# Kernel optimization log

Measured on AMD Instinct MI355X. Metric: run time of the kernel, lower is better.

The kernel has to match this reference:

```python
"""Interleaved hybrid decoder trunk: 4 residual layers alternating two causal token mixers.

Layer i uses mixer (i mod 2): even layers run an S5-style complex-diagonal state-space
mixer, odd layers run MoBA-style block-sparse attention with learned block choice.
Each layer is: h <- h + OutProj( Mixer(InProj(RMSNorm(h))) * SiLU(gate) ), where the
single combined input projection yields the mixer's inputs and a SiLU gate path.

Input  x: (BATCH, SEQ, D_MODEL) float32
Output  : (BATCH, SEQ, D_MODEL) float32
"""
import jax, jax.numpy as jnp
from jax import lax
import numpy as np

D_MODEL = 1024
BATCH = 1
SEQ = 16384
DEPTH = 4

N_MIXERS = 2
N_SSM_LAYERS = (DEPTH + 1) // 2
N_ATTN_LAYERS = DEPTH // 2
SSM_WIDTH = D_MODEL
SSM_GROUP = 16
SSM_GROUPS = SSM_WIDTH // SSM_GROUP
SSM_STATE = 64
DT_MIN = 1e-3
DT_MAX = 1e-1
HEAD_DIM = 128
N_HEADS = D_MODEL // HEAD_DIM
ATTN_WIDTH = N_HEADS * HEAD_DIM
ROT_DIM = HEAD_DIM // 4
ROPE_THETA = 500000.0
MOBA_BLOCK = 256
MOBA_TOPK = 3
Q_CHUNK = 128
NORM_EPS = 1e-6


def rms_norm(x, g):
    xf = x.astype(jnp.float32)
    y = xf * lax.rsqrt(jnp.mean(xf * xf, axis=-1, keepdims=True) + NORM_EPS)
    return (y * g.astype(jnp.float32)).astype(x.dtype)


def partial_rotary(x, pos):
    half = ROT_DIM // 2
    inv_freq = ROPE_THETA ** (-(jnp.arange(half, dtype=jnp.float32) * 2.0) / ROT_DIM)
    ang = pos.astype(jnp.float32)[:, None] * inv_freq[None, :]
    cos, sin = jnp.cos(ang), jnp.sin(ang)
    xf = x.astype(jnp.float32)
    x1, x2, rest = xf[..., :half], xf[..., half:ROT_DIM], xf[..., ROT_DIM:]
    out = jnp.concatenate([x1 * cos - x2 * sin, x2 * cos + x1 * sin, rest], axis=-1)
    return out.astype(x.dtype)


def _complex_linear_combine(e1, e2):
    a1r, a1i, b1r, b1i = e1
    a2r, a2i, b2r, b2i = e2
    ar = a2r * a1r - a2i * a1i
    ai = a2r * a1i + a2i * a1r
    br = a2r * b1r - a2i * b1i + b2r
    bi = a2r * b1i + a2i * b1r + b2i
    return (ar, ai, br, bi)


def s5_mixer(h, w_in, a_re, a_im, log_dt, b_re, b_im, c_re, c_im, d_skip, w_glu, b_glu, w_out):
    bsz, seq, _ = h.shape
    proj = h @ w_in
    u, z = proj[..., :SSM_WIDTH], proj[..., SSM_WIDTH:]
    uf = u.astype(jnp.float32)
    ug = uf.reshape(bsz, seq, SSM_GROUPS, SSM_GROUP)
    dt = jnp.exp(log_dt.astype(jnp.float32))[:, None]
    lr, li = a_re.astype(jnp.float32), a_im.astype(jnp.float32)
    mag = jnp.exp(lr * dt)
    ab_re, ab_im = mag * jnp.cos(li * dt), mag * jnp.sin(li * dt)
    den = lr * lr + li * li
    nr, ni = ab_re - 1.0, ab_im
    f_re = (nr * lr + ni * li) / den
    f_im = (ni * lr - nr * li) / den
    bu_re = jnp.einsum('blgc,gpc->blgp', ug, b_re.astype(jnp.float32))
    bu_im = jnp.einsum('blgc,gpc->blgp', ug, b_im.astype(jnp.float32))
    in_re = f_re * bu_re - f_im * bu_im
    in_im = f_re * bu_im + f_im * bu_re
    a_re_t = jnp.broadcast_to(ab_re, in_re.shape)
    a_im_t = jnp.broadcast_to(ab_im, in_re.shape)
    _, _, s_re, s_im = lax.associative_scan(
        _complex_linear_combine, (a_re_t, a_im_t, in_re, in_im), axis=1)
    y = (jnp.einsum('blgp,gcp->blgc', s_re, c_re.astype(jnp.float32))
         - jnp.einsum('blgp,gcp->blgc', s_im, c_im.astype(jnp.float32)))
    y = y.reshape(bsz, seq, SSM_WIDTH) + d_skip.astype(jnp.float32) * uf
    y = jax.nn.gelu(y)
    y = y * jax.nn.sigmoid(y @ w_glu.astype(jnp.float32) + b_glu.astype(jnp.float32))
    y = y.astype(h.dtype) * jax.nn.silu(z)
    return y @ w_out


def moba_mixer(h, w_in, q_gain, k_gain, w_out):
    bsz, seq, _ = h.shape
    proj = h @ w_in
    q, k, v, z = jnp.split(proj, 4, axis=-1)

    def heads(t):
        return t.reshape(bsz, seq, N_HEADS, HEAD_DIM).transpose(0, 2, 1, 3)

    pos = jnp.arange(seq)
    q = partial_rotary(rms_norm(heads(q), q_gain), pos)
    k = partial_rotary(rms_norm(heads(k), k_gain), pos)
    v = heads(v)
    n_blocks = -(-seq // MOBA_BLOCK)
    pad = n_blocks * MOBA_BLOCK - seq
    k_pad = jnp.pad(k, ((0, 0), (0, 0), (0, pad), (0, 0)))
    v_pad = jnp.pad(v, ((0, 0), (0, 0), (0, pad), (0, 0)))
    k_blocks = k_pad.reshape(bsz, N_HEADS, n_blocks, MOBA_BLOCK, HEAD_DIM)
    v_blocks = v_pad.reshape(bsz, N_HEADS, n_blocks, MOBA_BLOCK, HEAD_DIM)
    k_mean = jnp.mean(k_blocks.astype(jnp.float32), axis=3)
    top_k = min(MOBA_TOPK, n_blocks)
    scale = HEAD_DIM ** -0.5
    b_idx = jnp.arange(bsz)[:, None, None, None]
    h_idx = jnp.arange(N_HEADS)[None, :, None, None]
    blk_ids = jnp.arange(n_blocks)
    key_off = jnp.arange(MOBA_BLOCK)

    def chunk(c):
        start = c * Q_CHUNK
        qc = lax.dynamic_slice_in_dim(q, start, Q_CHUNK, axis=2).astype(jnp.float32)
        own = start // MOBA_BLOCK
        q_pos = start + jnp.arange(Q_CHUNK)
        gate = jnp.einsum('bhqd,bhnd->bhqn', qc, k_mean)
        gate = jnp.where(blk_ids[None, None, None, :] < own, gate, -jnp.inf)
        _, sel = lax.top_k(gate, top_k)
        sel_valid = sel < own
        k_sel = k_blocks[b_idx, h_idx, sel].astype(jnp.float32)
        v_sel = v_blocks[b_idx, h_idx, sel].astype(jnp.float32)
        s_sel = jnp.einsum('bhqd,bhqnkd->bhqnk', qc, k_sel) * scale
        s_sel = jnp.where(sel_valid[..., None], s_sel, -jnp.inf)
        k_own = lax.dynamic_slice_in_dim(k_pad, own * MOBA_BLOCK, MOBA_BLOCK, axis=2).astype(jnp.float32)
        v_own = lax.dynamic_slice_in_dim(v_pad, own * MOBA_BLOCK, MOBA_BLOCK, axis=2).astype(jnp.float32)
        s_own = jnp.einsum('bhqd,bhkd->bhqk', qc, k_own) * scale
        causal = (own * MOBA_BLOCK + key_off)[None, :] <= q_pos[:, None]
        s_own = jnp.where(causal, s_own, -jnp.inf)
        logits = jnp.concatenate(
            [s_own, s_sel.reshape(bsz, N_HEADS, Q_CHUNK, top_k * MOBA_BLOCK)], axis=-1)
        p = jax.nn.softmax(logits, axis=-1)
        p_own = p[..., :MOBA_BLOCK]
        p_sel = p[..., MOBA_BLOCK:].reshape(bsz, N_HEADS, Q_CHUNK, top_k, MOBA_BLOCK)
        o = (jnp.einsum('bhqk,bhkd->bhqd', p_own, v_own)
             + jnp.einsum('bhqnk,bhqnkd->bhqd', p_sel, v_sel))
        return o.astype(h.dtype)

    out = lax.map(chunk, jnp.arange(seq // Q_CHUNK))
    out = out.transpose(1, 0, 3, 2, 4).reshape(bsz, seq, ATTN_WIDTH)
    return (out * jax.nn.silu(z)) @ w_out


def setup_inputs(seed: int = 0) -> dict:
    key = jax.random.key(seed)
    ks = jax.random.split(key, 20)
    f32 = jnp.float32
    na, nb = N_SSM_LAYERS, N_ATTN_LAYERS
    G, P, C = SSM_GROUPS, SSM_STATE, SSM_GROUP
    x = jax.random.normal(ks[0], (BATCH, SEQ, D_MODEL), f32)
    norm_g = 1.0 + 0.02 * jax.random.normal(ks[1], (DEPTH, D_MODEL), f32)
    ssm_w_in = jax.random.normal(ks[2], (na, D_MODEL, 2 * SSM_WIDTH), f32) * D_MODEL ** -0.5
    ssm_a_re = -0.5 + 0.01 * jax.random.normal(ks[3], (na, G, P), f32)
    ssm_a_im = (jnp.pi * jnp.arange(P, dtype=f32))[None, None, :] + 0.01 * jax.random.normal(ks[4], (na, G, P), f32)
    ssm_log_dt = jax.random.uniform(ks[5], (na, G), f32, minval=float(np.log(DT_MIN)), maxval=float(np.log(DT_MAX)))
    ssm_b_re = jax.random.normal(ks[6], (na, G, P, C), f32) * (2 * C) ** -0.5
    ssm_b_im = jax.random.normal(ks[7], (na, G, P, C), f32) * (2 * C) ** -0.5
    ssm_c_re = jax.random.normal(ks[8], (na, G, C, P), f32) * P ** -0.5
    ssm_c_im = jax.random.normal(ks[9], (na, G, C, P), f32) * P ** -0.5
    ssm_d = jax.random.normal(ks[10], (na, SSM_WIDTH), f32)
    ssm_w_glu = jax.random.normal(ks[11], (na, SSM_WIDTH, SSM_WIDTH), f32) * SSM_WIDTH ** -0.5
    ssm_b_glu = 0.01 * jax.random.normal(ks[12], (na, SSM_WIDTH), f32)
    ssm_w_out = jax.random.normal(ks[13], (na, SSM_WIDTH, D_MODEL), f32) * SSM_WIDTH ** -0.5
    attn_w_in = jax.random.normal(ks[14], (nb, D_MODEL, 4 * ATTN_WIDTH), f32) * D_MODEL ** -0.5
    attn_q_gain = 1.0 + 0.02 * jax.random.normal(ks[15], (nb, HEAD_DIM), f32)
    attn_k_gain = 1.0 + 0.02 * jax.random.normal(ks[16], (nb, HEAD_DIM), f32)
    attn_w_out = jax.random.normal(ks[17], (nb, ATTN_WIDTH, D_MODEL), f32) * ATTN_WIDTH ** -0.5
    return {"x": x, "norm_g": norm_g, "ssm_w_in": ssm_w_in, "ssm_a_re": ssm_a_re,
            "ssm_a_im": ssm_a_im, "ssm_log_dt": ssm_log_dt, "ssm_b_re": ssm_b_re,
            "ssm_b_im": ssm_b_im, "ssm_c_re": ssm_c_re, "ssm_c_im": ssm_c_im,
            "ssm_d": ssm_d, "ssm_w_glu": ssm_w_glu, "ssm_b_glu": ssm_b_glu,
            "ssm_w_out": ssm_w_out, "attn_w_in": attn_w_in, "attn_q_gain": attn_q_gain,
            "attn_k_gain": attn_k_gain, "attn_w_out": attn_w_out}


def reference(x, norm_g, ssm_w_in, ssm_a_re, ssm_a_im, ssm_log_dt, ssm_b_re, ssm_b_im,
              ssm_c_re, ssm_c_im, ssm_d, ssm_w_glu, ssm_b_glu, ssm_w_out,
              attn_w_in, attn_q_gain, attn_k_gain, attn_w_out):
    h = x
    for i in range(DEPTH):
        hn = rms_norm(h, norm_g[i])
        j = i // N_MIXERS
        if i % N_MIXERS == 0:
            y = s5_mixer(hn, ssm_w_in[j], ssm_a_re[j], ssm_a_im[j], ssm_log_dt[j],
                         ssm_b_re[j], ssm_b_im[j], ssm_c_re[j], ssm_c_im[j], ssm_d[j],
                         ssm_w_glu[j], ssm_b_glu[j], ssm_w_out[j])
        else:
            y = moba_mixer(hn, attn_w_in[j], attn_q_gain[j], attn_k_gain[j], attn_w_out[j])
        h = h + y
    return h
```

## Files before the change

kernel.hip:

```cpp
#include <hip/hip_runtime.h>
#include <hip/hip_cooperative_groups.h>
#include <cstdio>
#include <cstdint>
namespace cg = cooperative_groups;

#define LAS __attribute__((address_space(3)))
typedef unsigned short bf16_t;
typedef short bf16x8 __attribute__((ext_vector_type(8)));
typedef short s16x4 __attribute__((ext_vector_type(4)));
typedef float f32x2 __attribute__((ext_vector_type(2)));
typedef float f32x4 __attribute__((ext_vector_type(4)));
typedef float f32x16 __attribute__((ext_vector_type(16)));
typedef unsigned u32x2 __attribute__((ext_vector_type(2)));
typedef unsigned u32x4 __attribute__((ext_vector_type(4)));
typedef __bf16 bf16v2 __attribute__((ext_vector_type(2)));

__device__ __forceinline__ unsigned pk2(float lo, float hi) { f32x2 v = {lo, hi}; bf16v2 b = __builtin_convertvector(v, bf16v2); return __builtin_bit_cast(unsigned, b); }
__device__ __forceinline__ float bflo(unsigned w) { return __uint_as_float(w << 16); }
__device__ __forceinline__ float bfhi(unsigned w) { return __uint_as_float(w & 0xffff0000u); }
__device__ __forceinline__ float sigmoidf_(float x) { return 1.0f / (1.0f + __expf(-x)); }
__device__ __forceinline__ float gelu_tanh(float y) { const float t = 0.7978845608028654f * (y + 0.044715f * y * y * y); const float e = __expf(2.0f * t); const float th = 1.0f - 2.0f / (e + 1.0f); return 0.5f * y * (1.0f + th); }

__device__ __forceinline__ int tid_l() { int t = threadIdx.x; asm volatile("" : "+v"(t)); return t; }
__device__ __forceinline__ int sg_l(int v) { v = __builtin_amdgcn_readfirstlane(v); asm volatile("" : "+s"(v)); return v; }
constexpr int L = 16384, DM = 1024, NH = 8, HD = 128, NBLK = 64;
constexpr size_t MiB = 1u << 20;
constexpr size_t WS_CTL = 0, WS_BAR = 16 * 1024, WS_KMEAN = 256 * 1024, WS_ROWSQ = 512 * 1024;
constexpr int LDS_BARST = 146432;
constexpr size_t WS_W = 1 * MiB, WS_TAB = 11 * MiB, WS_XN = 21 * MiB, WS_BIG = 53 * MiB;
constexpr size_t WS_U = WS_BIG, WS_Z = WS_BIG + 32 * MiB, WS_YG = WS_BIG + 64 * MiB, WS_Y2 = WS_BIG + 96 * MiB;
constexpr size_t WS_P1 = 181 * MiB, WS_P2 = 213 * MiB, WS_SLOC = 181 * MiB, WS_SIN = 213 * MiB;
constexpr size_t WS_LPART = 245 * MiB, WS_ROPE = 247 * MiB, WS_EP = 249 * MiB, WS_END = 251 * MiB;
constexpr int EP_STRIDE = 19 * 64 * 2;
constexpr int TAB_STRIDE = 147456;
constexpr int LIST_PER_HEAD = 516096;
__host__ __device__ __forceinline__ int list_off(int n) { return 16128 * n - 128 * n * (n - 1); }
constexpr int LDS_BYTES = 147456;
constexpr float NORM_EPS = 1e-6f;

namespace pg8 {
constexpr int BM = 256, BK = 64, HALF = 128, HTB = HALF * BK * 2, STAGE_BYTES = 8 * HTB, NXCD = 8, WGM = 8;
__host__ __device__ __forceinline__ int lds_byte(int r, int c) { const int st = (r >> 4) * 2 + (c >> 5), rr = r & 15, cc = c & 31, ob = rr * 64 + cc * 2; return st * 1024 + (ob ^ (((ob >> 9) & 1) << 5)); }
__host__ __device__ __forceinline__ void stage_rc(int b, int& R, int& C) { const int st = b / 1024, sb = b % 1024, swz = sb ^ (((sb >> 9) & 1) << 5); R = (st >> 1) * 16 + swz / 64; C = (st & 1) * 32 + (swz % 64) / 2; }
__host__ __device__ __forceinline__ int perm32(int rho) { const int n = rho >> 4, i = rho & 15; return 8 * (i >> 2) + 4 * n + (i & 3); }
struct Unit { int pm, pn; };
struct Gemm { const bf16_t* A; const bf16_t* Bt; int M, N, K; };
struct StaticOrder {
    int nM, nN, nwg, G, c;
    __host__ __device__ void init(int M, int N, int G_, int c_) { nM = M / BM; nN = N / BM; nwg = nM * nN; G = G_; c = c_; }
    __host__ __device__ bool next(int i, Unit& u) const {
        const long Lx = (long)i * G + c; if (Lx >= nwg) return false;
        int wgid = (int)Lx; { const int q = nwg / NXCD, r = nwg % NXCD, xcd = wgid % NXCD, off = wgid / NXCD; wgid = (xcd < r ? xcd * (q + 1) : r * (q + 1) + (xcd - r) * q) + off; }
        const int nig = WGM * nN, gid = wgid / nig, fm = gid * WGM, gsz = (nM - fm) < WGM ? (nM - fm) : WGM;
        u.pm = fm + ((wgid % nig) % gsz); u.pn = (wgid % nig) / gsz; return true;
    }
    __device__ __forceinline__ void a_ready(const Unit&) const {}
    __device__ __forceinline__ void done(const Unit&) const {}
};

struct EpiStore {
    static constexpr bool PERM = true, AFTER_DRAIN = false;
    bf16_t* O; int ldc; int split_cols; size_t split_stride; const float* rowsq;
    __device__ __forceinline__ void operator()(const f32x4 (&acc)[2][2][4][2], const Unit& u, int wr, int wc, int fr, int fq) const {
        const int row0 = u.pm * BM + wr * 64 + fr; int colt = u.pn * BM; bf16_t* base = O;
        if (split_cols) { const int t = colt / split_cols; base += (size_t)t * split_stride; colt -= t * split_cols; }
        const int col0 = colt + wc * 32 + 8 * fq;
#pragma unroll
        for (int ai = 0; ai < 2; ++ai)
#pragma unroll
            for (int m = 0; m < 4; ++m) { bf16_t* rowp = base + (size_t)(row0 + ai * HALF + m * 16) * ldc + col0;
                const float rs = rsqrtf(rowsq[row0 + ai * HALF + m * 16] * (1.f / 1024.f) + NORM_EPS);
#pragma unroll
                for (int bj = 0; bj < 2; ++bj) { const f32x4 v0 = acc[ai][bj][m][0] * rs, v1 = acc[ai][bj][m][1] * rs;
                    u32x4 w; w.x = pk2(v0[0], v0[1]); w.y = pk2(v0[2], v0[3]); w.z = pk2(v1[0], v1[1]); w.w = pk2(v1[2], v1[3]);
                    *(u32x4*)(rowp + bj * HALF) = w; } }
    }
};
struct EpiGlu {
    static constexpr bool PERM = true, AFTER_DRAIN = false;
    const bf16_t* YG; const bf16_t* Z; const float* bias; bf16_t* O;
    __device__ __forceinline__ void operator()(const f32x4 (&acc)[2][2][4][2], const Unit& u, int wr, int wc, int fr, int fq) const {
        const int row0 = u.pm * BM + wr * 64 + fr; const int col0 = u.pn * BM + wc * 32 + 8 * fq;
#pragma unroll
        for (int bj = 0; bj < 2; ++bj) {
            const f32x4 b0 = *(const f32x4*)(bias + col0 + bj * HALF), b1 = *(const f32x4*)(bias + col0 + bj * HALF + 4);
#pragma unroll
            for (int ai = 0; ai < 2; ++ai)
#pragma unroll
                for (int m = 0; m < 4; ++m) {
                    const size_t off = (size_t)(row0 + ai * HALF + m * 16) * DM + col0 + bj * HALF;
                    const u32x4 yv = *(const u32x4*)(YG + off), zv = *(const u32x4*)(Z + off);
                    const f32x4 v0 = acc[ai][bj][m][0] + b0, v1 = acc[ai][bj][m][1] + b1;
                    float r[8];
#pragma unroll
                    for (int q = 0; q < 4; ++q) {
                        const float a0 = q < 2 ? v0[2 * q] : v1[2 * q - 4], a1 = q < 2 ? v0[2 * q + 1] : v1[2 * q - 3];
                        const float y0 = bflo(yv[q]), y1 = bfhi(yv[q]), z0 = bflo(zv[q]), z1 = bfhi(zv[q]);
                        r[2 * q] = y0 * sigmoidf_(a0) * (z0 * sigmoidf_(z0)); r[2 * q + 1] = y1 * sigmoidf_(a1) * (z1 * sigmoidf_(z1));
                    }
                    u32x4 w; w.x = pk2(r[0], r[1]); w.y = pk2(r[2], r[3]); w.z = pk2(r[4], r[5]); w.w = pk2(r[6], r[7]);
                    *(u32x4*)(O + off) = w;
                }
        }
    }
};
struct EpiRes {
    static constexpr bool PERM = true, AFTER_DRAIN = false;
    const float* base; float* out; bf16_t* xn; float* rowsq;
    __device__ __forceinline__ void operator()(const f32x4 (&acc)[2][2][4][2], const Unit& u, int wr, int wc, int fr, int fq) const {
        const int row0 = u.pm * BM + wr * 64 + fr; const int col0 = u.pn * BM + wc * 32 + 8 * fq;
#pragma unroll
        for (int ai = 0; ai < 2; ++ai)
#pragma unroll
            for (int m = 0; m < 4; ++m) {
                float ss = 0.f;
#pragma unroll
                for (int bj = 0; bj < 2; ++bj) {
                    const size_t off = (size_t)(row0 + ai * HALF + m * 16) * DM + col0 + bj * HALF;
                    const f32x4 v0 = *(const f32x4*)(base + off) + acc[ai][bj][m][0], v1 = *(const f32x4*)(base + off + 4) + acc[ai][bj][m][1];
                    *(f32x4*)(out + off) = v0; *(f32x4*)(out + off + 4) = v1;
                    if (xn) {
                        u32x4 w; w.x = pk2(v0[0], v0[1]); w.y = pk2(v0[2], v0[3]); w.z = pk2(v1[0], v1[1]); w.w = pk2(v1[2], v1[3]);
                        *(u32x4*)(xn + off) = w;
                        ss += (v0[0] * v0[0] + v0[1] * v0[1]) + (v0[2] * v0[2] + v0[3] * v0[3]) + (v1[0] * v1[0] + v1[1] * v1[1]) + (v1[2] * v1[2] + v1[3] * v1[3]);
                    }
                }
                if (xn) { ss += __shfl_xor(ss, 16); ss += __shfl_xor(ss, 32); if (fq == 0) atomicAdd(rowsq + row0 + ai * HALF + m * 16, ss); }
            }
    }
};

template <class Epi, class Sched, bool ALIGN_EPI = false, bool SP2 = false>
__device__ __forceinline__ void gemm_phase(LAS unsigned char* lds, const Gemm g, const Sched& S, const Epi& E) {
    const int tid = tid_l(), wid = __builtin_amdgcn_readfirstlane(tid >> 6), lane = tid & 63, wr = wid >> 2, wc = wid & 3, fr = lane & 15, fq = lane >> 4;
    const int K = g.K, nt = K / BK;
    unsigned voffA[2], voffB[2];
#pragma unroll
    for (int i = 0; i < 2; ++i) { int R, C; stage_rc(tid * 16 + i * 8192, R, C); const int Rb = Epi::PERM ? ((R & ~31) + perm32(R & 31)) : R;
        voffA[i] = (unsigned)(R * K + C) * 2u; voffB[i] = (unsigned)(Rb * K + C) * 2u; }
    const size_t kstep = (size_t)(BK * 2);
    const size_t hstep = (size_t)HALF * K * 2;
    const size_t tstep = 2 * hstep;
    const unsigned ldsw = (unsigned)wid * 1024u;
    const int aoff = lds_byte(wr * 64 + fr, fq * 8), boff = lds_byte(wc * 32 + fr, fq * 8);
#define PG8_SA(b, h) (((b) * 2 + (h)) * HTB)
#define PG8_SB(b, h) ((4 + (b) * 2 + (h)) * HTB)
#define PG8_STAGE(bufoff, gbase, voff) do { _Pragma("unroll") for (int _i = 0; _i < 2; ++_i) \
        __builtin_amdgcn_global_load_lds((const unsigned*)((const char*)(gbase) + (voff)[_i]), (LAS unsigned*)(lds + (bufoff) + ldsw + _i * 8192), 16, 0, 0); } while (0)
#define PG8_LDA(dst, b, h) do { _Pragma("unroll") for (int m = 0; m < 4; ++m) _Pragma("unroll") for (int k = 0; k < 2; ++k) dst[m][k] = *(const LAS bf16x8*)(lds + PG8_SA(b, h) + aoff + m * 2048 + k * 1024); } while (0)
#define PG8_LDB(dst, b, h) do { _Pragma("unroll") for (int n = 0; n < 2; ++n) _Pragma("unroll") for (int k = 0; k < 2; ++k) dst[n][k] = *(const LAS bf16x8*)(lds + PG8_SB(b, h) + boff + n * 2048 + k * 1024); } while (0)
#define PG8_MMA(ai, bj, At, Bt) do { __builtin_amdgcn_s_setprio(1); _Pragma("unroll") for (int m = 0; m < 4; ++m) _Pragma("unroll") for (int n = 0; n < 2; ++n) _Pragma("unroll") for (int k = 0; k < 2; ++k) \
        acc[ai][bj][m][n] = __builtin_amdgcn_mfma_f32_16x16x32_bf16(Bt[n][k], At[m][k], acc[ai][bj][m][n], 0, 0, 0); __builtin_amdgcn_s_setprio(0); } while (0)
#define PG8_WAIT_V(n) asm volatile("s_waitcnt vmcnt(" #n ")" ::: "memory")
#define PG8_WAIT_L(n) asm volatile("s_waitcnt lgkmcnt(" #n ")" ::: "memory")
#define PG8_BAR __builtin_amdgcn_s_barrier()
#define PG8_SCHED __builtin_amdgcn_sched_barrier(0)
    Unit cur, nxt; int ui = 0;
    if (!S.next(0, cur)) return;
    f32x4 acc[2][2][4][2];
#pragma unroll
    for (int a = 0; a < 2; ++a)
#pragma unroll
        for (int b = 0; b < 2; ++b)
#pragma unroll
            for (int m = 0; m < 4; ++m)
#pragma unroll
                for (int n = 0; n < 2; ++n) acc[a][b][m][n] = (f32x4){0.f, 0.f, 0.f, 0.f};
    bf16x8 At[4][2], B0[2][2], B1[2][2];
    const char* cA = (const char*)g.A + (size_t)cur.pm * tstep; const char* cB = (const char*)g.Bt + (size_t)cur.pn * tstep;
    S.a_ready(cur);
    if constexpr (SP2) {
        PG8_STAGE(PG8_SB(0, 0), cB, voffB); PG8_STAGE(PG8_SB(0, 1), cB + hstep, voffB); PG8_STAGE(PG8_SA(0, 0), cA, voffA); PG8_STAGE(PG8_SA(0, 1), cA + hstep, voffA);
        if (wr == 1) PG8_BAR;
        PG8_WAIT_V(2); PG8_BAR;
        PG8_STAGE(PG8_SB(1, 0), cB + kstep, voffB); PG8_STAGE(PG8_SA(1, 0), cA + kstep, voffA); PG8_STAGE(PG8_SB(1, 1), cB + hstep + kstep, voffB);
        PG8_WAIT_V(6); PG8_BAR;
    } else {
        PG8_STAGE(PG8_SB(0, 0), cB, voffB); PG8_STAGE(PG8_SA(0, 0), cA, voffA); PG8_STAGE(PG8_SB(0, 1), cB + hstep, voffB); PG8_STAGE(PG8_SA(0, 1), cA + hstep, voffA);
        if (wr == 1) PG8_BAR;
        PG8_WAIT_V(4); PG8_BAR;
        PG8_STAGE(PG8_SB(1, 0), cB + kstep, voffB); PG8_STAGE(PG8_SA(1, 0), cA + kstep, voffA); PG8_STAGE(PG8_SB(1, 1), cB + hstep + kstep, voffB);
        PG8_WAIT_V(6); PG8_BAR;
    }
    for (;;) {
        const bool has_next = S.next(ui + 1, nxt);
        const char* nA = has_next ? (const char*)g.A + (size_t)nxt.pm * tstep : cA; const char* nB = has_next ? (const char*)g.Bt + (size_t)nxt.pn * tstep : cB;
        for (int t = 0; t < nt; t += 2) {
            const bool last = (t == nt - 2);
            const char* a1 = cA + (size_t)(t + 1) * kstep;
            const char* a2 = last ? nA : cA + (size_t)(t + 2) * kstep; const char* b2 = last ? nB : cB + (size_t)(t + 2) * kstep;
            const char* a3 = a2 + kstep; const char* b3 = b2 + kstep;
            if (last && has_next) S.a_ready(nxt);
            if constexpr (SP2) {
            PG8_LDB(B0, 0, 0); PG8_LDB(B1, 0, 1); PG8_SCHED; PG8_LDA(At, 0, 0); PG8_STAGE(PG8_SA(1, 1), a1 + hstep, voffA);
            PG8_WAIT_V(8); PG8_WAIT_L(0); PG8_BAR; PG8_MMA(0, 0, At, B0); PG8_MMA(0, 1, At, B1); PG8_BAR; PG8_SCHED;
            PG8_LDA(At, 0, 1); PG8_STAGE(PG8_SB(0, 0), b2, voffB); PG8_STAGE(PG8_SB(0, 1), b2 + hstep, voffB); PG8_STAGE(PG8_SA(0, 0), a2, voffA);
            PG8_WAIT_V(8); PG8_WAIT_L(0); PG8_BAR; PG8_MMA(1, 0, At, B0); PG8_MMA(1, 1, At, B1); PG8_BAR; PG8_SCHED;
            PG8_LDB(B0, 1, 0); PG8_LDB(B1, 1, 1); PG8_SCHED; PG8_LDA(At, 1, 0); PG8_STAGE(PG8_SA(0, 1), a2 + hstep, voffA);
            PG8_WAIT_V(8); PG8_WAIT_L(0); PG8_BAR; PG8_MMA(0, 0, At, B0); PG8_MMA(0, 1, At, B1); PG8_BAR; PG8_SCHED;
            PG8_LDA(At, 1, 1); PG8_STAGE(PG8_SB(1, 0), b3, voffB); PG8_STAGE(PG8_SB(1, 1), b3 + hstep, voffB); PG8_STAGE(PG8_SA(1, 0), a3, voffA);
            PG8_WAIT_V(8); PG8_WAIT_L(0); PG8_BAR; PG8_MMA(1, 0, At, B0); PG8_MMA(1, 1, At, B1); PG8_BAR; PG8_SCHED;
            } else {
            PG8_LDB(B0, 0, 0); PG8_SCHED; PG8_LDA(At, 0, 0); PG8_STAGE(PG8_SA(1, 1), a1 + hstep, voffA);
            PG8_WAIT_L(8); PG8_BAR; PG8_WAIT_L(0); PG8_MMA(0, 0, At, B0); PG8_BAR; PG8_SCHED;
            PG8_LDB(B1, 0, 1); PG8_STAGE(PG8_SB(0, 0), b2, voffB);
            PG8_BAR; PG8_WAIT_L(0); PG8_MMA(0, 1, At, B1); PG8_BAR;
            PG8_LDA(At, 0, 1); PG8_STAGE(PG8_SA(0, 0), a2, voffA);
            PG8_BAR; PG8_WAIT_L(0); PG8_MMA(1, 0, At, B0); PG8_BAR; PG8_SCHED;
            PG8_STAGE(PG8_SB(0, 1), b2 + hstep, voffB);
            PG8_WAIT_V(6); PG8_BAR; PG8_MMA(1, 1, At, B1); PG8_BAR;
            PG8_LDB(B0, 1, 0); PG8_SCHED; PG8_LDA(At, 1, 0); PG8_STAGE(PG8_SA(0, 1), a2 + hstep, voffA);
            PG8_WAIT_L(8); PG8_BAR; PG8_WAIT_L(0); PG8_MMA(0, 0, At, B0); PG8_BAR; PG8_SCHED;
            PG8_LDB(B1, 1, 1); PG8_STAGE(PG8_SB(1, 0), b3, voffB);
            PG8_BAR; PG8_WAIT_L(0); PG8_MMA(0, 1, At, B1); PG8_BAR;
            PG8_LDA(At, 1, 1); PG8_STAGE(PG8_SA(1, 0), a3, voffA);
            PG8_BAR; PG8_WAIT_L(0); PG8_MMA(1, 0, At, B0); PG8_BAR; PG8_SCHED;
            PG8_STAGE(PG8_SB(1, 1), b3 + hstep, voffB);
            PG8_WAIT_V(6); PG8_BAR; PG8_MMA(1, 1, At, B1); PG8_BAR;
            }
        }
        if constexpr (ALIGN_EPI) { if (wr == 0) PG8_BAR; }
        if constexpr (!Epi::AFTER_DRAIN) { E(acc, cur, wr, wc, fr, fq); S.done(cur); }
        if (!has_next) break;
#pragma unroll
        for (int a = 0; a < 2; ++a)
#pragma unroll
            for (int b = 0; b < 2; ++b)
#pragma unroll
                for (int m = 0; m < 4; ++m)
#pragma unroll
                    for (int n = 0; n < 2; ++n) acc[a][b][m][n] = (f32x4){0.f, 0.f, 0.f, 0.f};
        cur = nxt; cA = nA; cB = nB; ++ui;
        if constexpr (ALIGN_EPI) { if (wr == 1) PG8_BAR; }
    }
    PG8_WAIT_V(0);
    if constexpr (!ALIGN_EPI) { if (wr == 0) PG8_BAR; }
    PG8_BAR;
#undef PG8_SA
#undef PG8_SB
#undef PG8_STAGE
#undef PG8_LDA
#undef PG8_LDB
#undef PG8_MMA
#undef PG8_WAIT_V
#undef PG8_WAIT_L
#undef PG8_BAR
#undef PG8_SCHED
}
}

struct Args { const float* in[18]; float* out; unsigned char* ws; };
typedef const __attribute__((address_space(4))) Args* ArgsP;
__device__ __forceinline__ ArgsP launder(ArgsP p) { asm volatile("" : "+s"(p)); return p; }

#define MFMA16(a, b, c) __builtin_amdgcn_mfma_f32_16x16x32_bf16((a), (b), (c), 0, 0, 0)
#define MFMA32(a, b, c) __builtin_amdgcn_mfma_f32_32x32x16_bf16((a), (b), (c), 0, 0, 0)

__device__ __forceinline__ float wave_sum(float v) {
#pragma unroll
    for (int o = 1; o < 64; o <<= 1) v += __shfl_xor(v, o);
    return v;
}

__device__ __forceinline__ int head_perm(int x) { const int pos = x & 127; return (x & ~127) + (pos & 3) * 32 + (pos >> 2); }
template <int MODE, bool GAIN>
__device__ __forceinline__ void transpose_item(const float* W, int K, int N, bf16_t* WT, float* scr, int item, int lane, const float* gain = nullptr) {
    const int nblk = N / 32, kb = item / nblk, nb = item % nblk, k0 = 64 * kb, n0 = 32 * nb;
#pragma unroll 8
    for (int i = 0; i < 32; ++i) { const int kk = 2 * i + (lane >> 5); int sk = k0 + kk, sn = n0 + (lane & 31);
        if (MODE == 1 && sn >= 3072) sn = head_perm(sn);
        if (MODE == 2) sk = head_perm(sk);
        scr[kk * 33 + (lane & 31)] = W[(size_t)sk * N + sn] * (GAIN ? gain[sk] : 1.f); }
    __builtin_amdgcn_wave_barrier(); asm volatile("s_waitcnt lgkmcnt(0)" ::: "memory");
    const int c = lane & 7;
#pragma unroll
    for (int j = 0; j < 4; ++j) { const int n = (lane >> 3) + 8 * j; const float* s = scr + (8 * c) * 33 + n;
        u32x4 o; o.x = pk2(s[0 * 33], s[1 * 33]); o.y = pk2(s[2 * 33], s[3 * 33]); o.z = pk2(s[4 * 33], s[5 * 33]); o.w = pk2(s[6 * 33], s[7 * 33]);
        *(u32x4*)(WT + (size_t)(n0 + n) * K + k0 + 8 * c) = o; }
    asm volatile("s_waitcnt lgkmcnt(0)" ::: "memory"); __builtin_amdgcn_wave_barrier();
}

__device__ __forceinline__ void ssm_tables(ArgsP a, int j, int g, unsigned char* smem, unsigned char* tab) {
    float* Epow = (float*)smem;
    float* Bb = Epow + 17 * 64 * 2;
    float* Cc = Bb + 64 * 16 * 2;
    float* Fp = Cc + 16 * 64 * 2;
    float* Km = Fp + 128;
    const int tid = tid_l();
    const float* a_re = a->in[3] + (size_t)(j * 64 + g) * 64; const float* a_im = a->in[4] + (size_t)(j * 64 + g) * 64;
    const float* b_re = a->in[6] + (size_t)(j * 64 + g) * 64 * 16; const float* b_im = a->in[7] + (size_t)(j * 64 + g) * 64 * 16;
    const float* c_re = a->in[8] + (size_t)(j * 64 + g) * 16 * 64; const float* c_im = a->in[9] + (size_t)(j * 64 + g) * 16 * 64;
    { const float* ep = (const float*)(a->ws + WS_EP) + (size_t)(j * 64 + g) * EP_STRIDE;
      for (int e = tid; e < 17 * 64 * 2; e += 512) Epow[e] = ep[e];
      if (tid < 128) Fp[tid] = ep[18 * 128 + tid]; }
    __syncthreads();
    for (int e = tid; e < 1024; e += 512) {
        { const int p = e >> 4; const float fr_ = Fp[p * 2], fi_ = Fp[p * 2 + 1], br = b_re[e], bi = b_im[e];
          Bb[e * 2] = fr_ * br - fi_ * bi; Bb[e * 2 + 1] = fr_ * bi + fi_ * br; }
        Cc[e * 2] = c_re[e]; Cc[e * 2 + 1] = c_im[e];
    }
    __syncthreads();
    for (int e = tid; e < 4096; e += 512) {
        const int d = e >> 8, c = (e >> 4) & 15, c2 = e & 15; float acc = 0.f;
        for (int p = 0; p < 64; ++p) {
            const float ar = Epow[(d * 64 + p) * 2], ai = Epow[(d * 64 + p) * 2 + 1], br = Bb[(p * 16 + c2) * 2], bi = Bb[(p * 16 + c2) * 2 + 1];
            const float gr = ar * br - ai * bi, gi = ar * bi + ai * br;
            acc += Cc[(c * 64 + p) * 2] * gr - Cc[(c * 64 + p) * 2 + 1] * gi;
        }
        Km[e] = acc;
    }
    __syncthreads();
    for (int e = tid; e < 16 * 64; e += 512) {
        const int d = e >> 6, l = e & 63, c = l & 15, ts = l >> 5, c0 = ((l >> 4) & 1) * 8, dd = d - ts; float v[8];
#pragma unroll
        for (int jj = 0; jj < 8; ++jj) v[jj] = dd >= 0 ? Km[(dd * 16 + c) * 16 + c0 + jj] : 0.f;
        u32x4 w; w.x = pk2(v[0], v[1]); w.y = pk2(v[2], v[3]); w.z = pk2(v[4], v[5]); w.w = pk2(v[6], v[7]);
        *(u32x4*)(tab + d * 1024 + l * 16) = w;
    }
    for (int e = tid; e < 64 * 64; e += 512) {
        const int f = e >> 6, l = e & 63, mt = f >> 3, ks = f & 7, m = mt * 16 + (l & 15), p = m >> 1, ri = m & 1, tau = ks * 2 + (l >> 5), c0 = ((l >> 4) & 1) * 8;
        const float ar = Epow[((15 - tau) * 64 + p) * 2], ai = Epow[((15 - tau) * 64 + p) * 2 + 1]; float v[8];
#pragma unroll
        for (int jj = 0; jj < 8; ++jj) { const float br = Bb[(p * 16 + c0 + jj) * 2], bi = Bb[(p * 16 + c0 + jj) * 2 + 1]; v[jj] = ri == 0 ? (ar * br - ai * bi) : (ar * bi + ai * br); }
        u32x4 w; w.x = pk2(v[0], v[1]); w.y = pk2(v[2], v[3]); w.z = pk2(v[4], v[5]); w.w = pk2(v[6], v[7]);
        *(u32x4*)(tab + 16384 + f * 1024 + l * 16) = w;
    }
    for (int e = tid; e < 64 * 64; e += 512) {
        const int f = e >> 6, l = e & 63, t = f >> 2, kk = f & 3, c = l & 15, m0 = kk * 32 + (l >> 4) * 8; float v[8];
#pragma unroll
        for (int jj = 0; jj < 8; ++jj) { const int m = m0 + jj, p = m >> 1, ri = m & 1;
            const float ar = Epow[((t + 1) * 64 + p) * 2], ai = Epow[((t + 1) * 64 + p) * 2 + 1], cr = Cc[(c * 64 + p) * 2], ci = Cc[(c * 64 + p) * 2 + 1];
            v[jj] = ri == 0 ? (cr * ar - ci * ai) : -(cr * ai + ci * ar); }
        u32x4 w; w.x = pk2(v[0], v[1]); w.y = pk2(v[2], v[3]); w.z = pk2(v[4], v[5]); w.w = pk2(v[6], v[7]);
        *(u32x4*)(tab + 16384 + 65536 + f * 1024 + l * 16) = w;
    }
    __syncthreads();
}

__device__ __forceinline__ void pre0_phase(ArgsP a) {
    const int tid = tid_l(), G = sg_l(gridDim.x), bid = sg_l(blockIdx.x);
    unsigned char* ws = a->ws;
    float* rope = (float*)(ws + WS_ROPE);
    for (int e = bid * 512 + tid; e < L * 16; e += G * 512) {
        const int pos = e >> 4, i = e & 15;
        const double invf = exp(-(double)i * (1.0 / 16.0) * 13.122363377404328);
        double ang = (double)pos * invf; ang -= 6.283185307179586476925 * floor(ang / 6.283185307179586476925);
        rope[e * 2] = (float)cos(ang); rope[e * 2 + 1] = (float)sin(ang);
    }
    float* epb = (float*)(ws + WS_EP);
    for (int e = bid * 512 + tid; e < 2 * 64 * 19 * 64; e += G * 512) {
        const int p = e & 63, n = (e >> 6) % 19, jg = (e >> 6) / 19;
        const double dt = exp((double)a->in[5][jg]);
        const double lr = (double)a->in[3][(size_t)jg * 64 + p], li = (double)a->in[4][(size_t)jg * 64 + p];
        const double pw = n <= 16 ? (double)n : (n == 17 ? 512.0 : 1.0);
        const double mag = exp(lr * dt * pw); double ang = li * dt * pw; ang -= 6.283185307179586476925 * floor(ang / 6.283185307179586476925);
        double cr = cos(ang) * mag, ci = sin(ang) * mag;
        if (n == 18) { const double nr = cr - 1.0, ni = ci, den = lr * lr + li * li; cr = (nr * lr + ni * li) / den; ci = (ni * lr - nr * li) / den; }
        epb[(size_t)jg * EP_STRIDE + (n * 64 + p) * 2] = (float)cr; epb[(size_t)jg * EP_STRIDE + (n * 64 + p) * 2 + 1] = (float)ci;
    }
}
__device__ __forceinline__ void prep_phase(ArgsP a, int layer, const float* h, unsigned char* smem) {
    const int tid = tid_l(), lane = tid & 63, wave = tid >> 6, G = sg_l(gridDim.x), bid = sg_l(blockIdx.x);
    unsigned char* ws = a->ws;
    const int j = layer >> 1;
    if ((layer & 1) == 0) {
        for (int g = bid; g < 64; g += G) ssm_tables(a, j, g, smem, ws + WS_TAB + (size_t)g * TAB_STRIDE);
    }
    __syncthreads();
    float* scr = (float*)(smem + wave * 16384);
    const int gw = bid * 8 + wave, NGW = G * 8;
    bf16_t* Wb = (bf16_t*)(ws + WS_W);
    const float* gain = a->in[1] + layer * 1024;
    if ((layer & 1) == 0) {
        const float* w_in = a->in[2] + (size_t)j * 1024 * 2048; const float* w_glu = a->in[11] + (size_t)j * 1024 * 1024; const float* w_out = a->in[13] + (size_t)j * 1024 * 1024;
        for (int it = gw; it < 2048; it += NGW) {
            if (it < 1024) transpose_item<0, true>(w_in, 1024, 2048, Wb, scr, it, lane, gain);
            else if (it < 1536) transpose_item<0, false>(w_glu, 1024, 1024, Wb + 2048 * 1024, scr, it - 1024, lane);
            else transpose_item<0, false>(w_out, 1024, 1024, Wb + 3072 * 1024, scr, it - 1536, lane);
        }
    } else {
        const float* w_in = a->in[14] + (size_t)j * 1024 * 4096; const float* w_out = a->in[17] + (size_t)j * 1024 * 1024;
        for (int it = gw; it < 2560; it += NGW) {
            if (it < 2048) transpose_item<1, true>(w_in, 1024, 4096, Wb, scr, it, lane, gain);
            else transpose_item<2, false>(w_out, 1024, 1024, Wb + 4096 * 1024, scr, it - 2048, lane);
        }
    }
    if (layer == 0) {
        bf16_t* XN = (bf16_t*)(ws + WS_XN); float* rowsq = (float*)(ws + WS_ROWSQ);
        for (int m = gw; m < L; m += NGW) {
            const f32x4* xr = (const f32x4*)(h + (size_t)m * DM) + lane;
            f32x4 v[4]; float s = 0.f;
#pragma unroll
            for (int q = 0; q < 4; ++q) { v[q] = xr[64 * q]; s += (v[q].x * v[q].x + v[q].y * v[q].y) + (v[q].z * v[q].z + v[q].w * v[q].w); }
            s = wave_sum(s);
            if (lane == 0) rowsq[m] = s;
            u32x2* o8 = (u32x2*)(XN + (size_t)m * DM) + lane;
#pragma unroll
            for (int q = 0; q < 4; ++q) { u32x2 w; w.x = pk2(v[q].x, v[q].y); w.y = pk2(v[q].z, v[q].w); o8[64 * q] = w; }
        }
    }
}

__device__ __forceinline__ void ssm_s1(ArgsP a, unsigned char* smem) {
    const int tid = tid_l(), lane = tid & 63, wave = tid >> 6, G = sg_l(gridDim.x);
    unsigned char* ws = a->ws;
    const bf16_t* U = (const bf16_t*)(ws + WS_U); float* SL = (float*)(ws + WS_SLOC);
    { float* rowsq = (float*)(ws + WS_ROWSQ); for (int e = sg_l(blockIdx.x) * 512 + tid; e < L; e += G * 512) rowsq[e] = 0.f; }
    for (int unit = sg_l(blockIdx.x); unit < 256; unit += G) {
        const int g = unit >> 2, qtr = unit & 3;
        __syncthreads();
        { const u32x4* src = (const u32x4*)(ws + WS_TAB + (size_t)g * TAB_STRIDE + 16384); u32x4* dst = (u32x4*)smem;
          for (int e = tid; e < 4096; e += 512) dst[e] = src[e]; }
        __syncthreads();
#pragma unroll 1
        for (int nt = 0; nt < 2; ++nt) {
            const int chunk0 = qtr * 256 + wave * 32 + nt * 16, n = lane & 15;
            bf16x8 B[8];
#pragma unroll
            for (int ks = 0; ks < 8; ++ks) B[ks] = *(const bf16x8*)(U + (size_t)((chunk0 + n) * 16 + ks * 2 + (lane >> 5)) * DM + g * 16 + ((lane >> 4) & 1) * 8);
#pragma unroll
            for (int mt = 0; mt < 8; ++mt) {
                f32x4 acc = {0.f, 0.f, 0.f, 0.f};
#pragma unroll
                for (int ks = 0; ks < 8; ++ks) { const bf16x8 A = *(const bf16x8*)(smem + (mt * 8 + ks) * 1024 + lane * 16); acc = MFMA16(A, B[ks], acc); }
                *(f32x4*)(SL + ((size_t)(chunk0 + n) * 64 + g) * 128 + mt * 16 + (lane >> 4) * 4) = acc;
                asm volatile("" ::: "memory");
            }
        }
    }
}
__device__ __forceinline__ void ssm_s2(ArgsP a, int j, unsigned char* smem) {
    const int tid = tid_l(), G = sg_l(gridDim.x);
    unsigned char* ws = a->ws;
    const float* SL = (const float*)(ws + WS_SLOC); unsigned* SIN = (unsigned*)(ws + WS_SIN);
    float* ex = (float*)smem;
    for (int unit = sg_l(blockIdx.x); unit < 256; unit += G) {
        const int seg = tid >> 4, sl = tid & 15, st = unit * 16 + sl, g = st >> 6, p = st & 63;
        const float* ep = (const float*)(ws + WS_EP) + (size_t)(j * 64 + g) * EP_STRIDE;
        const float e16r = ep[(16 * 64 + p) * 2], e16i = ep[(16 * 64 + p) * 2 + 1], eSr = ep[(17 * 64 + p) * 2], eSi = ep[(17 * 64 + p) * 2 + 1];
        const float* src = SL + ((size_t)(seg * 32) * 64 + g) * 128 + 2 * p;
        f32x2 v[32];
#pragma unroll
        for (int i = 0; i < 32; ++i) v[i] = *(const f32x2*)(src + (size_t)i * 8192);
        float sr = 0.f, si = 0.f;
#pragma unroll
        for (int i = 0; i < 32; ++i) { const float nr = e16r * sr - e16i * si + v[i].x, ni = e16r * si + e16i * sr + v[i].y; sr = nr; si = ni; }
        __syncthreads();
        ex[(seg * 16 + sl) * 2] = sr; ex[(seg * 16 + sl) * 2 + 1] = si;
        __syncthreads();
        float cr = 0.f, ci = 0.f;
        for (int s = 0; s < seg; ++s) { const float xr = ex[(s * 16 + sl) * 2], xi = ex[(s * 16 + sl) * 2 + 1]; const float nr = eSr * cr - eSi * ci + xr, ni = eSr * ci + eSi * cr + xi; cr = nr; ci = ni; }
        unsigned* dst = SIN + ((size_t)(seg * 32) * 64 + g) * 64 + p;
#pragma unroll
        for (int i = 0; i < 32; ++i) {
            dst[(size_t)i * 4096] = pk2(cr, ci);
            const float nr = e16r * cr - e16i * ci + v[i].x, ni = e16r * ci + e16i * cr + v[i].y; cr = nr; ci = ni;
        }
    }
}
__device__ __forceinline__ void ssm_s3(ArgsP a, int j, unsigned char* smem) {
    const int tid = tid_l(), lane = tid & 63, wave = tid >> 6, G = sg_l(gridDim.x);
    unsigned char* ws = a->ws;
    const bf16_t* U = (const bf16_t*)(ws + WS_U); const bf16_t* SIN = (const bf16_t*)(ws + WS_SIN); bf16_t* YG = (bf16_t*)(ws + WS_YG);
    const float* dsk = a->in[10] + j * 1024;
    for (int unit = sg_l(blockIdx.x); unit < 256; unit += G) {
        const int g = unit >> 2, qtr = unit & 3;
        __syncthreads();
        { const u32x4* srcF = (const u32x4*)(ws + WS_TAB + (size_t)g * TAB_STRIDE); u32x4* dst = (u32x4*)smem;
          for (int e = tid; e < 1024; e += 512) dst[e] = srcF[e];
          const u32x4* srcC = (const u32x4*)(ws + WS_TAB + (size_t)g * TAB_STRIDE + 16384 + 65536);
          for (int e = tid; e < 4096; e += 512) dst[1024 + e] = srcC[e]; }
        __syncthreads();
        const unsigned char* Fl = smem; const unsigned char* Wl = smem + 16384;
        const int n = lane & 15, cq = (lane >> 4) * 4;
        const f32x4 dv = *(const f32x4*)(dsk + g * 16 + cq);
#pragma unroll 1
        for (int nt = 0; nt < 2; ++nt) {
            const int chunk = qtr * 256 + wave * 32 + nt * 16 + n;
            bf16x8 Bu[8], Bs[4];
#pragma unroll
            for (int ks = 0; ks < 8; ++ks) Bu[ks] = *(const bf16x8*)(U + (size_t)(chunk * 16 + ks * 2 + (lane >> 5)) * DM + g * 16 + ((lane >> 4) & 1) * 8);
#pragma unroll
            for (int kk = 0; kk < 4; ++kk) Bs[kk] = *(const bf16x8*)(SIN + ((size_t)chunk * 64 + g) * 128 + kk * 32 + (lane >> 4) * 8);
#pragma unroll
            for (int t = 0; t < 16; ++t) {
                f32x4 acc = {0.f, 0.f, 0.f, 0.f};
#pragma unroll
                for (int i = 0; i <= t / 2; ++i) { const bf16x8 A = *(const bf16x8*)(Fl + (t - 2 * i) * 1024 + lane * 16); acc = MFMA16(A, Bu[i], acc); }
#pragma unroll
                for (int kk = 0; kk < 4; ++kk) { const bf16x8 A = *(const bf16x8*)(Wl + (t * 4 + kk) * 1024 + lane * 16); acc = MFMA16(A, Bs[kk], acc); }
                const size_t off = (size_t)(chunk * 16 + t) * DM + g * 16 + cq;
                const u32x2 uv = *(const u32x2*)(U + off);
                const float y0 = gelu_tanh(acc[0] + dv[0] * bflo(uv.x)), y1 = gelu_tanh(acc[1] + dv[1] * bfhi(uv.x));
                const float y2 = gelu_tanh(acc[2] + dv[2] * bflo(uv.y)), y3 = gelu_tanh(acc[3] + dv[3] * bfhi(uv.y));
                u32x2 w; w.x = pk2(y0, y1); w.y = pk2(y2, y3);
                *(u32x2*)(YG + off) = w;
                asm volatile("" ::: "memory");
            }
        }
    }
}

constexpr int QK_STRIDE = 4096;
constexpr int KL_STRIDE = 272, VL_STRIDE = 520, VT_OFF = 256 * KL_STRIDE;

__device__ __forceinline__ void attn_a1(ArgsP a, int j, unsigned char* smem, int dry) {
    const int tid = tid_l(), G = sg_l(gridDim.x);
    unsigned char* ws = a->ws;
    bf16_t* QKVZ = (bf16_t*)(ws + WS_BIG); const float* rope = (const float*)(ws + WS_ROPE); float* kmean = (float*)(ws + WS_KMEAN);
    if (sg_l(blockIdx.x) == 0) ((unsigned*)(ws + WS_CTL))[tid] = 0u;
    if (!dry) { float* rowsq = (float*)(ws + WS_ROWSQ); for (int e = sg_l(blockIdx.x) * 512 + tid; e < L; e += G * 512) rowsq[e] = 0.f; }
    const int seg = tid & 15, rg = tid >> 4;
    const float* qg = a->in[15] + j * 128 + seg * 8; const float* kg = a->in[16] + j * 128 + seg * 8;
    float gq[8], gk[8];
#pragma unroll
    for (int i = 0; i < 8; ++i) { gq[i] = qg[i]; gk[i] = kg[i]; }
    float* red = (float*)(smem + 72 * 1024);
    for (int unit = sg_l(blockIdx.x); unit < 512; unit += G) {
        const int h = unit & 7, b = unit >> 3;
        float ksum[8];
#pragma unroll
        for (int i = 0; i < 8; ++i) ksum[i] = 0.f;
        __syncthreads();
#pragma unroll 1
        for (int pb = 0; pb < 2; ++pb) {
            u32x4 rq[4], rk[4], rv[4]; f32x2 rp[4][8];
#pragma unroll
            for (int p4 = 0; p4 < 4; ++p4) {
                const int t = b * 256 + (pb * 4 + p4) * 32 + rg;
                const bf16_t* p = QKVZ + (size_t)t * QK_STRIDE + h * 128 + seg * 8;
                rq[p4] = *(const u32x4*)p; rk[p4] = *(const u32x4*)(p + 1024); rv[p4] = *(const u32x4*)(p + 2048);
#pragma unroll
                for (int i = 0; i < 8; ++i) rp[p4][i] = *(const f32x2*)(rope + ((size_t)t * 16 + (seg & 1) * 8 + i) * 2);
            }
#pragma unroll
            for (int p4 = 0; p4 < 4; ++p4) {
                const int ps = pb * 4 + p4, t = b * 256 + ps * 32 + rg;
#pragma unroll
                for (int which = 0; which < 2; ++which) {
                    bf16_t* p = QKVZ + (size_t)t * QK_STRIDE + which * 1024 + h * 128 + seg * 8;
                    const u32x4 raw = which == 0 ? rq[p4] : rk[p4];
                    float x[8];
#pragma unroll
                    for (int q = 0; q < 4; ++q) { x[2 * q] = bflo(raw[q]); x[2 * q + 1] = bfhi(raw[q]); }
                    float ss = 0.f;
#pragma unroll
                    for (int i = 0; i < 8; ++i) ss += x[i] * x[i];
                    ss += __shfl_xor(ss, 1); ss += __shfl_xor(ss, 2); ss += __shfl_xor(ss, 4); ss += __shfl_xor(ss, 8);
                    const float rstd = rsqrtf(ss * (1.f / 128.f) + NORM_EPS);
#pragma unroll
                    for (int i = 0; i < 8; ++i) x[i] = x[i] * rstd * (which == 0 ? gq[i] : gk[i]);
                    float y[8];
#pragma unroll
                    for (int i = 0; i < 8; ++i) {
                        const float o = __shfl_xor(x[i], 2);
                        y[i] = x[i];
                        if (seg < 2) y[i] = x[i] * rp[p4][i].x - o * rp[p4][i].y;
                        else if (seg < 4) y[i] = x[i] * rp[p4][i].x + o * rp[p4][i].y;
                    }
                    u32x4 w; w.x = pk2(y[0], y[1]); w.y = pk2(y[2], y[3]); w.z = pk2(y[4], y[5]); w.w = pk2(y[6], y[7]);
                    if (!dry) *(u32x4*)p = w;
                    if (which == 1) {
#pragma unroll
                        for (int i = 0; i < 8; ++i) ksum[i] += y[i];
                    }
                }
                { const int key = ps * 32 + rg; *(u32x4*)(smem + key * 256 + ((seg ^ ((key >> 3) & 15)) * 16)) = rv[p4]; }
            }
        }
#pragma unroll
        for (int i = 0; i < 8; ++i) red[rg * 128 + seg * 8 + i] = ksum[i];
        __syncthreads();
        if (tid < 128) { float s = 0.f;
#pragma unroll
            for (int r = 0; r < 32; ++r) s += red[r * 128 + tid];
            if (!dry) kmean[((size_t)h * 64 + b) * 128 + tid] = s * (1.f / 256.f); }
        for (int e = tid; e < 4096; e += 512) {
            const int ko = e & 31, d = e >> 5, key0 = ko * 8;
            unsigned short v[8];
#pragma unroll
            for (int i = 0; i < 8; ++i) v[i] = *(const unsigned short*)(smem + (key0 + i) * 256 + (((d >> 3) ^ (ko & 15)) * 16) + (d & 7) * 2);
            u32x4 w; w.x = v[0] | ((unsigned)v[1] << 16); w.y = v[2] | ((unsigned)v[3] << 16); w.z = v[4] | ((unsigned)v[5] << 16); w.w = v[6] | ((unsigned)v[7] << 16);
            if (!dry) *(u32x4*)(QKVZ + (size_t)(b * 256 + 2 * d + (key0 >> 7)) * QK_STRIDE + 2048 + h * 128 + (key0 & 127)) = w;
        }
    }
}

__device__ __forceinline__ bool gate_better(float v, int i, float w, int k) { return v > w || (v == w && i < k); }
#define TOP3_INSERT(s_, n_) do { const float _s = (s_); const int _n = (n_); \
    const bool _b1 = gate_better(_s, _n, v1, i1), _b2 = gate_better(_s, _n, v2, i2), _b3 = gate_better(_s, _n, v3, i3); \
    const float _nv3 = _b2 ? v2 : (_b3 ? _s : v3); const int _ni3 = _b2 ? i2 : (_b3 ? _n : i3); \
    const float _nv2 = _b1 ? v1 : (_b2 ? _s : v2); const int _ni2 = _b1 ? i1 : (_b2 ? _n : i2); \
    const float _nv1 = _b1 ? _s : v1; const int _ni1 = _b1 ? _n : i1; \
    v1 = _nv1; i1 = _ni1; v2 = _nv2; i2 = _ni2; v3 = _nv3; i3 = _ni3; } while (0)
__device__ __forceinline__ void attn_a2(ArgsP a, unsigned char* smem, int dry) {
    const int tid = tid_l(), lane = tid & 63, wave = tid >> 6, G = sg_l(gridDim.x), r = lane & 31, hh = lane >> 5;
    unsigned char* ws = a->ws;
    const bf16_t* QKVZ = (const bf16_t*)(ws + WS_BIG); const float* kmean = (const float*)(ws + WS_KMEAN);
    unsigned* cnt = (unsigned*)(ws + WS_CTL); unsigned short* lists = (unsigned short*)(ws + WS_TAB);
    unsigned* cntl = (unsigned*)smem; unsigned* basel = cntl + 64;
    int cur_h = -1;
    bf16x8 Khi[2][8], Klo[2][8];
    for (int unit = sg_l(blockIdx.x); unit < 512; unit += G) {
        const int h = unit & 7, b = unit >> 3;
        if (b == 0) continue;
        if (h != cur_h) {
            cur_h = h;
#pragma unroll
            for (int tl = 0; tl < 2; ++tl)
#pragma unroll
                for (int kk = 0; kk < 8; ++kk) {
                    const float* kp = kmean + ((size_t)h * 64 + tl * 32 + r) * 128 + kk * 16 + hh * 8;
                    const f32x4 x0 = *(const f32x4*)kp, x1 = *(const f32x4*)(kp + 4);
                    u32x4 hi; hi.x = pk2(x0[0], x0[1]); hi.y = pk2(x0[2], x0[3]); hi.z = pk2(x1[0], x1[1]); hi.w = pk2(x1[2], x1[3]);
                    u32x4 lo; lo.x = pk2(x0[0] - bflo(hi.x), x0[1] - bfhi(hi.x)); lo.y = pk2(x0[2] - bflo(hi.y), x0[3] - bfhi(hi.y));
                    lo.z = pk2(x1[0] - bflo(hi.z), x1[1] - bfhi(hi.z)); lo.w = pk2(x1[2] - bflo(hi.w), x1[3] - bfhi(hi.w));
                    Khi[tl][kk] = __builtin_bit_cast(bf16x8, hi); Klo[tl][kk] = __builtin_bit_cast(bf16x8, lo);
                }
        }
        const int t = b * 256 + wave * 32 + r;
        bf16x8 qf[8];
#pragma unroll
        for (int kk = 0; kk < 8; ++kk) qf[kk] = *(const bf16x8*)(QKVZ + (size_t)t * QK_STRIDE + h * 128 + kk * 16 + hh * 8);
        float v1 = -INFINITY, v2 = -INFINITY, v3 = -INFINITY; int i1 = 1 << 20, i2 = 1 << 20, i3 = 1 << 20;
#pragma unroll
        for (int tl = 0; tl < 2; ++tl) {
            if (tl == 1 && b <= 32) break;
            f32x16 Gt;
#pragma unroll
            for (int i = 0; i < 16; ++i) Gt[i] = 0.f;
#pragma unroll
            for (int kk = 0; kk < 8; ++kk) { Gt = MFMA32(Khi[tl][kk], qf[kk], Gt); Gt = MFMA32(Klo[tl][kk], qf[kk], Gt); }
#pragma unroll
            for (int i = 0; i < 16; ++i) { const int n = tl * 32 + (i & 3) + 8 * (i >> 2) + 4 * hh; if (n < b) TOP3_INSERT(Gt[i], n); }
        }
        {
            const float w1 = __shfl_xor(v1, 32), w2 = __shfl_xor(v2, 32), w3 = __shfl_xor(v3, 32);
            const int k1 = __shfl_xor(i1, 32), k2 = __shfl_xor(i2, 32), k3 = __shfl_xor(i3, 32);
            TOP3_INSERT(w1, k1); TOP3_INSERT(w2, k2); TOP3_INSERT(w3, k3);
        }
        __syncthreads();
        if (tid < 64) cntl[tid] = 0u;
        __syncthreads();
        unsigned lp1 = 0u, lp2 = 0u, lp3 = 0u;
        if (hh == 0) {
            if (i1 < 64) lp1 = atomicAdd(&cntl[i1], 1u);
            if (i2 < 64) lp2 = atomicAdd(&cntl[i2], 1u);
            if (i3 < 64) lp3 = atomicAdd(&cntl[i3], 1u);
        }
        __syncthreads();
        if (tid < 64) { const unsigned c = cntl[tid]; basel[tid] = (c && !dry) ? atomicAdd(&cnt[h * 64 + tid], c) : 0u; }
        __syncthreads();
        if (hh == 0 && !dry) {
            unsigned short* lh = lists + (size_t)h * LIST_PER_HEAD;
            if (i1 < 64) lh[list_off(i1) + basel[i1] + lp1] = (unsigned short)(t);
            if (i2 < 64) lh[list_off(i2) + basel[i2] + lp2] = (unsigned short)(t | (1 << 14));
            if (i3 < 64) lh[list_off(i3) + basel[i3] + lp3] = (unsigned short)(t | (2 << 14));
        }
    }
}

__device__ __forceinline__ void load_kv(const bf16_t* QKVZ, int h, int n, unsigned char* smem) {
    const int tid = tid_l();
    for (int e = tid; e < 4096; e += 512) {
        const int key = e >> 4, pc = e & 15;
        *(u32x4*)(smem + key * KL_STRIDE + pc * 16) = *(const u32x4*)(QKVZ + (size_t)(n * 256 + key) * QK_STRIDE + 1024 + h * 128 + pc * 8);
    }
    for (int e = tid; e < 4096; e += 512) {
        const int d = e >> 5, pc = e & 31, key0 = pc * 8;
        const u32x4 v = *(const u32x4*)(QKVZ + (size_t)(n * 256 + 2 * d + (key0 >> 7)) * QK_STRIDE + 2048 + h * 128 + (key0 & 127));
        u32x2* dst = (u32x2*)(smem + VT_OFF + d * VL_STRIDE + pc * 16);
        dst[0] = (u32x2){v.x, v.y}; dst[1] = (u32x2){v.z, v.w};
    }
}
__device__ __forceinline__ void attn_core(const unsigned char* smem, const bf16x8 (&qf)[8], int nkt, int mask_kt, int qidx, float c1, float c2, f32x16 (&O)[4], float& lsum) {
    const int lane = tid_l() & 63, r = lane & 31, hh = lane >> 5;
    for (int kt = 0; kt < nkt; ++kt) {
        f32x16 S;
#pragma unroll
        for (int i = 0; i < 16; ++i) S[i] = 0.f;
#pragma unroll
        for (int kk = 0; kk < 8; ++kk) { const bf16x8 A = *(const bf16x8*)(smem + (kt * 32 + r) * KL_STRIDE + (kk * 16 + hh * 8) * 2); S = MFMA32(A, qf[kk], S); }
        float p[16];
#pragma unroll
        for (int i = 0; i < 16; ++i) { p[i] = exp2f(S[i] * c1 - c2);
            if (kt == mask_kt) { const int key = kt * 32 + (i & 3) + 8 * (i >> 2) + 4 * hh; if (key > qidx) p[i] = 0.f; }
            lsum += p[i]; }
#pragma unroll
        for (int s = 0; s < 2; ++s) {
            u32x4 pw; pw.x = pk2(p[8 * s], p[8 * s + 1]); pw.y = pk2(p[8 * s + 2], p[8 * s + 3]); pw.z = pk2(p[8 * s + 4], p[8 * s + 5]); pw.w = pk2(p[8 * s + 6], p[8 * s + 7]);
            const bf16x8 pa = __builtin_bit_cast(bf16x8, pw);
#pragma unroll
            for (int dt = 0; dt < 4; ++dt) {
                const unsigned char* vp = smem + VT_OFF + (dt * 32 + r) * VL_STRIDE + (kt * 32 + 16 * s + 4 * hh) * 2;
                const s16x4 lo = *(const s16x4*)vp, hi = *(const s16x4*)(vp + 16);
                const bf16x8 Bv = __builtin_shufflevector(lo, hi, 0, 1, 2, 3, 4, 5, 6, 7);
                O[dt] = MFMA32(pa, Bv, O[dt]);
            }
        }
    }
}
__device__ __forceinline__ float attn_ref(ArgsP a, int j) {
    const int lane = tid_l() & 63;
    float mq = fmaxf(fabsf(a->in[15][j * 128 + lane]), fabsf(a->in[15][j * 128 + 64 + lane]));
    float mk = fmaxf(fabsf(a->in[16][j * 128 + lane]), fabsf(a->in[16][j * 128 + 64 + lane]));
#pragma unroll
    for (int o = 1; o < 64; o <<= 1) { mq = fmaxf(mq, __shfl_xor(mq, o)); mk = fmaxf(mk, __shfl_xor(mk, o)); }
    return 11.313708499f * mq * mk;
}
constexpr int LDS_LQ = 141312;

__device__ __forceinline__ void attn_a3(ArgsP a, int j, unsigned char* smem) {
    const int tid = tid_l(), lane = tid & 63, wave = tid >> 6, G = sg_l(gridDim.x), r = lane & 31, hh = lane >> 5;
    unsigned char* ws = a->ws;
    const bf16_t* QKVZ = (const bf16_t*)(ws + WS_BIG);
    const unsigned* cnt = (const unsigned*)(ws + WS_CTL); const unsigned short* lists = (const unsigned short*)(ws + WS_TAB);
    float* lpart = (float*)(ws + WS_LPART);
    int* pre = (int*)(smem + 140 * 1024);
    const float ref = attn_ref(a, j), c1 = 0.08838834764831845f * 1.4426950408889634f, c2 = ref * 1.4426950408889634f;
    __syncthreads();
    { const int c = (int)cnt[tid]; pre[tid] = (c + 255) >> 8; }
    __syncthreads();
    for (int o = 1; o < 512; o <<= 1) { const int v = pre[tid] + (tid >= o ? pre[tid - o] : 0); __syncthreads(); pre[tid] = v; __syncthreads(); }
    const int total = pre[511]; const int bidx = sg_l(blockIdx.x);
    const int t_lo = (int)(((long)total * bidx) / G), t_hi = (int)(((long)total * (bidx + 1)) / G);
    int cur_pr = -1;
    int e_cur = -1; bf16x8 qf[8];
    auto tile_info = [&](int tile, int& pr, int& tl) { int lo = 0, hi = 511; while (lo < hi) { const int mid = (lo + hi) >> 1; if (pre[mid] > tile) hi = mid; else lo = mid + 1; } pr = lo; tl = tile - (pr ? pre[pr - 1] : 0); };
    auto load_entry = [&](int tile) -> int { int pr, tl; tile_info(tile, pr, tl); const int h = pr >> 6, n = pr & 63, c = (int)cnt[pr]; const int li = tl * 256 + wave * 32 + r; const bool valid = li < c;
        const unsigned e = lists[(size_t)h * LIST_PER_HEAD + list_off(n) + (valid ? li : 0)]; return (int)e | (valid ? 0x10000 : 0); };
    if (t_lo < t_hi) { e_cur = load_entry(t_lo); int pr, tl; tile_info(t_lo, pr, tl); const int h = pr >> 6;
#pragma unroll
        for (int kk = 0; kk < 8; ++kk) qf[kk] = *(const bf16x8*)(QKVZ + (size_t)(e_cur & 0x3fff) * QK_STRIDE + h * 128 + kk * 16 + hh * 8); }
    for (int tile = t_lo; tile < t_hi; ++tile) {
        int pr, tl; tile_info(tile, pr, tl);
        const int h = pr >> 6, n = pr & 63;
        if (pr != cur_pr) { __syncthreads(); load_kv(QKVZ, h, n, smem); __syncthreads(); cur_pr = pr; }
        int e_nxt = -1; bf16x8 qn[8];
        if (tile + 1 < t_hi) { e_nxt = load_entry(tile + 1); int pr2, tl2; tile_info(tile + 1, pr2, tl2); const int h2 = pr2 >> 6;
#pragma unroll
            for (int kk = 0; kk < 8; ++kk) qn[kk] = *(const bf16x8*)(QKVZ + (size_t)(e_nxt & 0x3fff) * QK_STRIDE + h2 * 128 + kk * 16 + hh * 8); }
        else {
#pragma unroll
            for (int kk = 0; kk < 8; ++kk) qn[kk] = qf[kk];
        }
        f32x16 O[4];
#pragma unroll
        for (int dt = 0; dt < 4; ++dt)
#pragma unroll
            for (int i = 0; i < 16; ++i) O[dt][i] = 0.f;
        float lsum = 0.f;
        attn_core(smem, qf, 8, -1, 0, c1, c2, O, lsum);
        lsum += __shfl_xor(lsum, 32);
        if (hh == 0 && (e_cur & 0x10000)) lpart[((size_t)((e_cur >> 14) & 3) * L + (e_cur & 0x3fff)) * 8 + h] = lsum;
#pragma unroll
        for (int i = 0; i < 16; ++i) {
            const int ei = __shfl(e_cur, (i & 3) + 8 * (i >> 2) + 4 * hh);
            if (ei & 0x10000) {
                const int slot = (ei >> 14) & 3, ti = ei & 0x3fff;
                bf16_t* P = (bf16_t*)(ws + (slot == 0 ? WS_XN : (slot == 1 ? WS_P1 : WS_P2))) + (size_t)ti * DM + h * 128 + r * 4;
                u32x2 w; w.x = pk2(O[0][i], O[1][i]); w.y = pk2(O[2][i], O[3][i]);
                *(u32x2*)P = w;
            }
        }
        e_cur = e_nxt;
#pragma unroll
        for (int kk = 0; kk < 8; ++kk) qf[kk] = qn[kk];
    }
}
__device__ __forceinline__ void attn_a4(ArgsP a, int j, unsigned char* smem, int dry) {
    const int tid = tid_l(), lane = tid & 63, wave = tid >> 6, G = sg_l(gridDim.x), r = lane & 31, hh = lane >> 5;
    unsigned char* ws = a->ws;
    const bf16_t* QKVZ = (const bf16_t*)(ws + WS_BIG); const float* lpart = (const float*)(ws + WS_LPART);
    const float ref = attn_ref(a, j), c1 = 0.08838834764831845f * 1.4426950408889634f, c2 = ref * 1.4426950408889634f;
    float* lq = (float*)(smem + LDS_LQ) + wave * 32;
    const int qt = wave < 4 ? wave : 11 - wave;
    for (int unit = sg_l(blockIdx.x); unit < 512; unit += G) {
        const int h = unit & 7, b = unit >> 3;
        __syncthreads(); load_kv(QKVZ, h, b, smem); __syncthreads();
        const int qidx = qt * 32 + r, t = b * 256 + qidx;
        bf16x8 qf[8];
#pragma unroll
        for (int kk = 0; kk < 8; ++kk) qf[kk] = *(const bf16x8*)(QKVZ + (size_t)t * QK_STRIDE + h * 128 + kk * 16 + hh * 8);
        f32x16 O[4];
#pragma unroll
        for (int dt = 0; dt < 4; ++dt)
#pragma unroll
            for (int i = 0; i < 16; ++i) O[dt][i] = 0.f;
        float lsum = 0.f;
        attn_core(smem, qf, qt + 1, qt, qidx, c1, c2, O, lsum);
        lsum += __shfl_xor(lsum, 32);
        const int nsel = b < 3 ? b : 3;
        for (int s = 0; s < nsel; ++s) lsum += lpart[((size_t)s * L + t) * 8 + h];
        if (hh == 0) lq[r] = 1.0f / lsum;
        __builtin_amdgcn_wave_barrier(); asm volatile("s_waitcnt lgkmcnt(0)" ::: "memory");
#pragma unroll
        for (int i = 0; i < 16; ++i) {
            const int qi = (i & 3) + 8 * (i >> 2) + 4 * hh; const size_t ti = (size_t)(b * 256 + qt * 32 + qi);
            const float inv = lq[qi];
            float o0 = O[0][i], o1 = O[1][i], o2 = O[2][i], o3 = O[3][i];
            for (int s = 0; s < nsel; ++s) {
                const u32x2 pv = *(const u32x2*)((const bf16_t*)(ws + (s == 0 ? WS_XN : (s == 1 ? WS_P1 : WS_P2))) + ti * DM + h * 128 + r * 4);
                o0 += bflo(pv.x); o1 += bfhi(pv.x); o2 += bflo(pv.y); o3 += bfhi(pv.y);
            }
            const u32x2 zv = *(const u32x2*)(QKVZ + ti * QK_STRIDE + 3072 + h * 128 + r * 4);
            const float z0 = bflo(zv.x), z1 = bfhi(zv.x), z2 = bflo(zv.y), z3 = bfhi(zv.y);
            u32x2 w; w.x = pk2(o0 * inv * z0 * sigmoidf_(z0), o1 * inv * z1 * sigmoidf_(z1)); w.y = pk2(o2 * inv * z2 * sigmoidf_(z2), o3 * inv * z3 * sigmoidf_(z3));
            if (!dry) *(u32x2*)((bf16_t*)(ws + WS_XN) + ti * DM + h * 128 + r * 4) = w;
        }
        __builtin_amdgcn_wave_barrier();
    }
}

#define XB_TMO      128
#define XB_XCNT(j)  (256  + 64 * (j))
#define XB_XSUB(j)  (1280 + 64 * (j))
#define XB_XGEN(j)  (2304 + 64 * (j))
#define XB_TOP      3328
#define XB_TOPGEN   3392
#define XCD_BAR_WORDS 3456
#define XB_SPIN_CAP (1u << 22)
__device__ __forceinline__ unsigned xb_ld(unsigned* p)              { return __hip_atomic_load(p, __ATOMIC_RELAXED, __HIP_MEMORY_SCOPE_AGENT); }
__device__ __forceinline__ unsigned xb_add(unsigned* p, unsigned v) { return __hip_atomic_fetch_add(p, v, __ATOMIC_RELAXED, __HIP_MEMORY_SCOPE_AGENT); }
__device__ __forceinline__ unsigned xb_xcc_id() { return (unsigned)__builtin_amdgcn_s_getreg((3 << 11) | 20) & 0xFu; }
#define XB_SPIN(cond, bar) do { unsigned _sp = 0; while (cond) { __builtin_amdgcn_s_sleep(1); \
    if ((++_sp & 255u) == 0u) { if (xb_ld(&(bar)[XB_TMO])) break; if (_sp > XB_SPIN_CAP) { atomicAdd(&(bar)[XB_TMO], 1u); break; } } } } while (0)
struct XcdBarrier { unsigned* bar; unsigned x; volatile LAS unsigned* st; };
__device__ __forceinline__ XcdBarrier xcd_barrier_post(unsigned* bar, volatile LAS unsigned* st) {
    XcdBarrier b; b.bar = bar; b.x = xb_xcc_id(); b.st = st;
    if (threadIdx.x == 0) (void)xb_add(&bar[XB_XCNT(b.x)], 1u);
    return b;
}
__device__ __forceinline__ void xcd_barrier_complete(unsigned* bar, unsigned x, unsigned& nloc, unsigned& nx) {
    const unsigned G = gridDim.x * gridDim.y * gridDim.z;
    unsigned sum, cnt, mine, sp = 0u;
    for (;;) {
        sum = 0u; cnt = 0u; mine = 0u;
#pragma unroll
        for (unsigned j = 0; j < 16; ++j) { const unsigned c = xb_ld(&bar[XB_XCNT(j)]); sum += c; cnt += (c > 0u) ? 1u : 0u; mine = (j == x) ? c : mine; }
        if (sum == G) break;
        __builtin_amdgcn_s_sleep(1);
        if ((++sp & 255u) == 0u) { if (xb_ld(&bar[XB_TMO])) break; if (sp > XB_SPIN_CAP) { atomicAdd(&bar[XB_TMO], 1u); break; } }
    }
    nloc = mine > 0u ? mine : 1u; nx = cnt > 0u ? cnt : 1u;
}
__device__ __forceinline__ void xcd_barrier(const XcdBarrier& b) {
    asm volatile("s_waitcnt vmcnt(0)" ::: "memory");
    __syncthreads();
    if (threadIdx.x == 0) {
        unsigned* bar = b.bar;
        __builtin_amdgcn_s_waitcnt(0);
        unsigned nloc = b.st[0], nx = b.st[1];
        if (nloc == 0u) { xcd_barrier_complete(bar, b.x, nloc, nx); b.st[0] = nloc; b.st[1] = nx; }
        const unsigned old = xb_add(&bar[XB_XSUB(b.x)], 1u);
        const unsigned gen = old / nloc;
        if (old + 1u == (gen + 1u) * nloc) {
            __builtin_amdgcn_fence(__ATOMIC_RELEASE, "agent");
            asm volatile("s_waitcnt vmcnt(0)" ::: "memory");
            const unsigned og = xb_add(&bar[XB_TOP], 1u);
            const unsigned tg = og / nx;
            if (og + 1u == (tg + 1u) * nx) xb_add(&bar[XB_TOPGEN], 1u);
            else XB_SPIN(xb_ld(&bar[XB_TOPGEN]) == tg, bar);
            __builtin_amdgcn_fence(__ATOMIC_ACQUIRE, "agent");
            xb_add(&bar[XB_XGEN(b.x)], 1u);
            asm volatile("s_waitcnt vmcnt(0)" ::: "memory");
        } else {
            XB_SPIN(xb_ld(&bar[XB_XGEN(b.x)]) == gen, bar);
            __builtin_amdgcn_fence(__ATOMIC_ACQUIRE, "agent");
            asm volatile("s_waitcnt vmcnt(0)" ::: "memory");
        }
    }
    __syncthreads();
}
#ifndef PH_MASK
#define PH_MASK 0xFFFF
#endif
#define PH(b) ((PH_MASK >> (b)) & 1)
#ifndef REP_MASK
#define REP_MASK 0
#endif
#ifndef XSYNC
#define XSYNC 0
#endif
#define REP(b) for (int _r = 0; _r < 1 + ((REP_MASK >> (b)) & 1); ++_r)
__global__ void __launch_bounds__(512, 2) hybrid_fwd(Args a_unused) {
    extern __shared__ __attribute__((aligned(16))) unsigned char smem[];
    cg::grid_group grid = cg::this_grid();
    LAS unsigned char* lds = (LAS unsigned char*)smem;
    const ArgsP ap = (ArgsP)__builtin_amdgcn_kernarg_segment_ptr();
    if (threadIdx.x < 2) ((volatile LAS unsigned*)(lds + LDS_BARST))[threadIdx.x] = 0u;
    __syncthreads();
    if (blockIdx.x == 0) for (int e = threadIdx.x; e < XCD_BAR_WORDS; e += 512) ((unsigned*)(ap->ws + WS_BAR))[e] = 0u;

#define a launder(ap)
#define ws (launder(ap)->ws)
#define Wb ((bf16_t*)(ws + WS_W))
#define XN ((bf16_t*)(ws + WS_XN))
    REP(0) if (PH(0)) pre0_phase(a);
    grid.sync();
    const XcdBarrier xbar = xcd_barrier_post((unsigned*)(ws + WS_BAR), (volatile LAS unsigned*)(lds + LDS_BARST));
    for (int _x = 0; _x < XSYNC; ++_x) xcd_barrier(xbar);
    REP(0) if (PH(0)) prep_phase(a, 0, a->in[0], smem);
    xcd_barrier(xbar);
#pragma unroll 1
    for (int layer = 0; layer < 4; ++layer) {
        const int j = layer >> 1;
        if ((layer & 1) == 0) {
            REP(1) if (PH(1)) { pg8::Gemm g{layer == 0 ? XN : (bf16_t*)(ws + WS_Y2), Wb, L, 2048, 1024}; pg8::StaticOrder S; S.init(L, 2048, sg_l(gridDim.x), sg_l(blockIdx.x));
              pg8::EpiStore E{(bf16_t*)(ws + WS_U), 1024, 1024, (size_t)(WS_Z - WS_U) / 2, (const float*)(ws + WS_ROWSQ)};
              pg8::gemm_phase<pg8::EpiStore, pg8::StaticOrder, true, true>(lds, g, S, E); }
            xcd_barrier(xbar);
            REP(2) if (PH(2)) ssm_s1(a, smem);
            xcd_barrier(xbar);
            REP(3) if (PH(3)) ssm_s2(a, j, smem);
            xcd_barrier(xbar);
            REP(4) if (PH(4)) ssm_s3(a, j, smem);
            xcd_barrier(xbar);
            REP(5) if (PH(5)) { pg8::Gemm g{(const bf16_t*)(ws + WS_YG), Wb + 2048 * 1024, L, 1024, 1024}; pg8::StaticOrder S; S.init(L, 1024, sg_l(gridDim.x), sg_l(blockIdx.x));
              pg8::EpiGlu E{(const bf16_t*)(ws + WS_YG), (const bf16_t*)(ws + WS_Z), a->in[12] + j * 1024, (bf16_t*)(ws + WS_Y2)};
              pg8::gemm_phase<pg8::EpiGlu, pg8::StaticOrder, true, true>(lds, g, S, E); }
            xcd_barrier(xbar);
            REP(6) if (PH(6)) { pg8::Gemm g{(const bf16_t*)(ws + WS_Y2), Wb + 3072 * 1024, L, 1024, 1024}; pg8::StaticOrder S; S.init(L, 1024, sg_l(gridDim.x), sg_l(blockIdx.x));
              pg8::EpiRes E{layer == 0 ? a->in[0] : (const float*)a->out, a->out, layer < 3 ? XN : (bf16_t*)nullptr, (float*)(ws + WS_ROWSQ)};
              pg8::gemm_phase<pg8::EpiRes, pg8::StaticOrder, true, true>(lds, g, S, E); }
            xcd_barrier(xbar);
        } else {
            REP(7) if (PH(7)) { pg8::Gemm g{XN, Wb, L, 4096, 1024}; pg8::StaticOrder S; S.init(L, 4096, sg_l(gridDim.x), sg_l(blockIdx.x));
              pg8::EpiStore E{(bf16_t*)(ws + WS_BIG), 4096, 0, 0, (const float*)(ws + WS_ROWSQ)};
              pg8::gemm_phase<pg8::EpiStore, pg8::StaticOrder, true, true>(lds, g, S, E); }
            xcd_barrier(xbar);
            REP(8) if (PH(8)) attn_a1(a, j, smem, sg_l(_r == 0 && ((REP_MASK >> 8) & 1)));
            xcd_barrier(xbar);
            REP(9) if (PH(9)) attn_a2(a, smem, sg_l(_r == 0 && ((REP_MASK >> 9) & 1)));
            xcd_barrier(xbar);
            REP(10) if (PH(10)) attn_a3(a, j, smem);
            xcd_barrier(xbar);
            REP(11) if (PH(11)) attn_a4(a, j, smem, sg_l(_r == 0 && ((REP_MASK >> 11) & 1)));
            xcd_barrier(xbar);
            REP(12) if (PH(12)) { pg8::Gemm g{XN, Wb + 4096 * 1024, L, 1024, 1024}; pg8::StaticOrder S; S.init(L, 1024, sg_l(gridDim.x), sg_l(blockIdx.x));
              pg8::EpiRes E{(const float*)a->out, a->out, layer < 3 ? (bf16_t*)(ws + WS_Y2) : (bf16_t*)nullptr, (float*)(ws + WS_ROWSQ)};
              pg8::gemm_phase<pg8::EpiRes, pg8::StaticOrder, true, true>(lds, g, S, E); }
            xcd_barrier(xbar);
        }
        if (layer < 3) { REP(13) if (PH(13)) prep_phase(a, layer + 1, a->out, smem); xcd_barrier(xbar); }
    }
}

#undef a
#undef ws
#undef Wb
#undef XN
extern "C" void kernel_launch(void* const* d_in, const int* in_sizes, int n_in, void* d_out, int out_size, void* d_ws, size_t ws_size, hipStream_t stream) {
    static int grid = 0;
    if (grid == 0) {
        if (n_in != 18 || out_size != L * DM || ws_size < WS_END) { fprintf(stderr, "kernel_launch: unexpected shapes (n_in %d, out %d, ws %zu)\n", n_in, out_size, ws_size); grid = -1; return; }
        int dev = 0, cus = 0, per_cu = 0;
        (void)hipGetDevice(&dev); (void)hipDeviceGetAttribute(&cus, hipDeviceAttributeMultiprocessorCount, dev);
        (void)hipFuncSetAttribute((const void*)hybrid_fwd, hipFuncAttributeMaxDynamicSharedMemorySize, LDS_BYTES);
        (void)hipOccupancyMaxActiveBlocksPerMultiprocessor(&per_cu, (const void*)hybrid_fwd, 512, LDS_BYTES);
        if (per_cu < 1) { fprintf(stderr, "kernel_launch: occupancy query says %d blocks per CU\n", per_cu); per_cu = 1; }
        grid = cus * 1;
        if (grid > 256) grid = 256;
    }
    if (grid < 0) return;
    Args a{};
    for (int i = 0; i < 18; ++i) a.in[i] = (const float*)d_in[i];
    a.out = (float*)d_out; a.ws = (unsigned char*)d_ws;
    void* args[] = {&a};
    hipError_t e = hipLaunchCooperativeKernel((const void*)hybrid_fwd, dim3(grid), dim3(512), args, LDS_BYTES, stream);
    if (e != hipSuccess) fprintf(stderr, "cooperative launch failed: %s (grid %d)\n", hipGetErrorString(e), grid);
}
```

Measured before the change: 1.730 ms.

## Store SSM u and yg in group-major layout and prefetch tiles in attention and SSM

The SSM input u (and the yg tensor read by the GLU GEMM) moves to a group-major layout of [group][row][16], so the per-group SSM scan stages read contiguous memory instead of 2-byte strided rows. The GLU GEMM gets a matching A-operand addressing mode. Separately, the shared-memory staging loops in the SSM phases and in load_kv are unrolled so all global loads are issued before any LDS stores. attn_core also preloads K fragments and V for the next key tile ahead of the softmax and uses the raw exp2 intrinsic. The layout change has to stay consistent across every producer and consumer of u and yg, and holding the prefetched data in registers raises register pressure.

```diff
diff --git a/kernel.hip b/kernel.hip
--- a/kernel.hip
+++ b/kernel.hip
@@ -39,6 +39,7 @@
 constexpr float NORM_EPS = 1e-6f;
 
 namespace pg8 {
+constexpr int M_ROWS = 16384;
 constexpr int BM = 256, BK = 64, HALF = 128, HTB = HALF * BK * 2, STAGE_BYTES = 8 * HTB, NXCD = 8, WGM = 8;
 __host__ __device__ __forceinline__ int lds_byte(int r, int c) { const int st = (r >> 4) * 2 + (c >> 5), rr = r & 15, cc = c & 31, ob = rr * 64 + cc * 2; return st * 1024 + (ob ^ (((ob >> 9) & 1) << 5)); }
 __host__ __device__ __forceinline__ void stage_rc(int b, int& R, int& C) { const int st = b / 1024, sb = b % 1024, swz = sb ^ (((sb >> 9) & 1) << 5); R = (st >> 1) * 16 + swz / 64; C = (st & 1) * 32 + (swz % 64) / 2; }
@@ -60,20 +61,20 @@
 
 struct EpiStore {
     static constexpr bool PERM = true, AFTER_DRAIN = false;
-    bf16_t* O; int ldc; int split_cols; size_t split_stride; const float* rowsq;
+    bf16_t* O; int ldc; int split_cols; size_t split_stride; const float* rowsq; int ugm;
     __device__ __forceinline__ void operator()(const f32x4 (&acc)[2][2][4][2], const Unit& u, int wr, int wc, int fr, int fq) const {
         const int row0 = u.pm * BM + wr * 64 + fr; int colt = u.pn * BM; bf16_t* base = O;
         if (split_cols) { const int t = colt / split_cols; base += (size_t)t * split_stride; colt -= t * split_cols; }
-        const int col0 = colt + wc * 32 + 8 * fq;
+        const int col0 = colt + wc * 32 + 8 * fq; const bool gm = ugm && base == O;
 #pragma unroll
         for (int ai = 0; ai < 2; ++ai)
 #pragma unroll
-            for (int m = 0; m < 4; ++m) { bf16_t* rowp = base + (size_t)(row0 + ai * HALF + m * 16) * ldc + col0;
+            for (int m = 0; m < 4; ++m) { bf16_t* rowp = gm ? base + ((size_t)(col0 >> 4) * M_ROWS + (row0 + ai * HALF + m * 16)) * 16 + (col0 & 15) : base + (size_t)(row0 + ai * HALF + m * 16) * ldc + col0;
                 const float rs = rsqrtf(rowsq[row0 + ai * HALF + m * 16] * (1.f / 1024.f) + NORM_EPS);
 #pragma unroll
                 for (int bj = 0; bj < 2; ++bj) { const f32x4 v0 = acc[ai][bj][m][0] * rs, v1 = acc[ai][bj][m][1] * rs;
                     u32x4 w; w.x = pk2(v0[0], v0[1]); w.y = pk2(v0[2], v0[3]); w.z = pk2(v1[0], v1[1]); w.w = pk2(v1[2], v1[3]);
-                    *(u32x4*)(rowp + bj * HALF) = w; } }
+                    *(u32x4*)(rowp + (gm ? (size_t)bj * 8 * M_ROWS * 16 : (size_t)bj * HALF)) = w; } }
     }
 };
 struct EpiGlu {
@@ -89,7 +90,8 @@
 #pragma unroll
                 for (int m = 0; m < 4; ++m) {
                     const size_t off = (size_t)(row0 + ai * HALF + m * 16) * DM + col0 + bj * HALF;
-                    const u32x4 yv = *(const u32x4*)(YG + off), zv = *(const u32x4*)(Z + off);
+                    const int colg = col0 + bj * HALF;
+                    const u32x4 yv = *(const u32x4*)(YG + ((size_t)(colg >> 4) * M_ROWS + (row0 + ai * HALF + m * 16)) * 16 + (colg & 15)), zv = *(const u32x4*)(Z + off);
                     const f32x4 v0 = acc[ai][bj][m][0] + b0, v1 = acc[ai][bj][m][1] + b1;
                     float r[8];
 #pragma unroll
@@ -130,17 +132,18 @@
     }
 };
 
-template <class Epi, class Sched, bool ALIGN_EPI = false, bool SP2 = false>
+template <class Epi, class Sched, bool ALIGN_EPI = false, bool SP2 = false, bool AGM = false>
 __device__ __forceinline__ void gemm_phase(LAS unsigned char* lds, const Gemm g, const Sched& S, const Epi& E) {
     const int tid = tid_l(), wid = __builtin_amdgcn_readfirstlane(tid >> 6), lane = tid & 63, wr = wid >> 2, wc = wid & 3, fr = lane & 15, fq = lane >> 4;
     const int K = g.K, nt = K / BK;
     unsigned voffA[2], voffB[2];
 #pragma unroll
     for (int i = 0; i < 2; ++i) { int R, C; stage_rc(tid * 16 + i * 8192, R, C); const int Rb = Epi::PERM ? ((R & ~31) + perm32(R & 31)) : R;
-        voffA[i] = (unsigned)(R * K + C) * 2u; voffB[i] = (unsigned)(Rb * K + C) * 2u; }
+        voffA[i] = AGM ? (unsigned)(((C >> 4) * M_ROWS + R) * 16 + (C & 15)) * 2u : (unsigned)(R * K + C) * 2u; voffB[i] = (unsigned)(Rb * K + C) * 2u; }
     const size_t kstep = (size_t)(BK * 2);
     const size_t hstep = (size_t)HALF * K * 2;
     const size_t tstep = 2 * hstep;
+    const size_t kstepA = AGM ? (size_t)4 * M_ROWS * 32 : kstep, hstepA = AGM ? (size_t)HALF * 32 : hstep, tstepA = 2 * hstepA;
     const unsigned ldsw = (unsigned)wid * 1024u;
     const int aoff = lds_byte(wr * 64 + fr, fq * 8), boff = lds_byte(wc * 32 + fr, fq * 8);
 #define PG8_SA(b, h) (((b) * 2 + (h)) * HTB)
@@ -167,41 +170,41 @@
 #pragma unroll
                 for (int n = 0; n < 2; ++n) acc[a][b][m][n] = (f32x4){0.f, 0.f, 0.f, 0.f};
     bf16x8 At[4][2], B0[2][2], B1[2][2];
-    const char* cA = (const char*)g.A + (size_t)cur.pm * tstep; const char* cB = (const char*)g.Bt + (size_t)cur.pn * tstep;
+    const char* cA = (const char*)g.A + (size_t)cur.pm * tstepA; const char* cB = (const char*)g.Bt + (size_t)cur.pn * tstep;
     S.a_ready(cur);
     if constexpr (SP2) {
-        PG8_STAGE(PG8_SB(0, 0), cB, voffB); PG8_STAGE(PG8_SB(0, 1), cB + hstep, voffB); PG8_STAGE(PG8_SA(0, 0), cA, voffA); PG8_STAGE(PG8_SA(0, 1), cA + hstep, voffA);
+        PG8_STAGE(PG8_SB(0, 0), cB, voffB); PG8_STAGE(PG8_SB(0, 1), cB + hstep, voffB); PG8_STAGE(PG8_SA(0, 0), cA, voffA); PG8_STAGE(PG8_SA(0, 1), cA + hstepA, voffA);
         if (wr == 1) PG8_BAR;
         PG8_WAIT_V(2); PG8_BAR;
-        PG8_STAGE(PG8_SB(1, 0), cB + kstep, voffB); PG8_STAGE(PG8_SA(1, 0), cA + kstep, voffA); PG8_STAGE(PG8_SB(1, 1), cB + hstep + kstep, voffB);
+        PG8_STAGE(PG8_SB(1, 0), cB + kstep, voffB); PG8_STAGE(PG8_SA(1, 0), cA + kstepA, voffA); PG8_STAGE(PG8_SB(1, 1), cB + hstep + kstep, voffB);
         PG8_WAIT_V(6); PG8_BAR;
     } else {
-        PG8_STAGE(PG8_SB(0, 0), cB, voffB); PG8_STAGE(PG8_SA(0, 0), cA, voffA); PG8_STAGE(PG8_SB(0, 1), cB + hstep, voffB); PG8_STAGE(PG8_SA(0, 1), cA + hstep, voffA);
+        PG8_STAGE(PG8_SB(0, 0), cB, voffB); PG8_STAGE(PG8_SA(0, 0), cA, voffA); PG8_STAGE(PG8_SB(0, 1), cB + hstep, voffB); PG8_STAGE(PG8_SA(0, 1), cA + hstepA, voffA);
         if (wr == 1) PG8_BAR;
         PG8_WAIT_V(4); PG8_BAR;
-        PG8_STAGE(PG8_SB(1, 0), cB + kstep, voffB); PG8_STAGE(PG8_SA(1, 0), cA + kstep, voffA); PG8_STAGE(PG8_SB(1, 1), cB + hstep + kstep, voffB);
+        PG8_STAGE(PG8_SB(1, 0), cB + kstep, voffB); PG8_STAGE(PG8_SA(1, 0), cA + kstepA, voffA); PG8_STAGE(PG8_SB(1, 1), cB + hstep + kstep, voffB);
         PG8_WAIT_V(6); PG8_BAR;
     }
     for (;;) {
         const bool has_next = S.next(ui + 1, nxt);
-        const char* nA = has_next ? (const char*)g.A + (size_t)nxt.pm * tstep : cA; const char* nB = has_next ? (const char*)g.Bt + (size_t)nxt.pn * tstep : cB;
+        const char* nA = has_next ? (const char*)g.A + (size_t)nxt.pm * tstepA : cA; const char* nB = has_next ? (const char*)g.Bt + (size_t)nxt.pn * tstep : cB;
         for (int t = 0; t < nt; t += 2) {
             const bool last = (t == nt - 2);
-            const char* a1 = cA + (size_t)(t + 1) * kstep;
-            const char* a2 = last ? nA : cA + (size_t)(t + 2) * kstep; const char* b2 = last ? nB : cB + (size_t)(t + 2) * kstep;
-            const char* a3 = a2 + kstep; const char* b3 = b2 + kstep;
+            const char* a1 = cA + (size_t)(t + 1) * kstepA;
+            const char* a2 = last ? nA : cA + (size_t)(t + 2) * kstepA; const char* b2 = last ? nB : cB + (size_t)(t + 2) * kstep;
+            const char* a3 = a2 + kstepA; const char* b3 = b2 + kstep;
             if (last && has_next) S.a_ready(nxt);
             if constexpr (SP2) {
-            PG8_LDB(B0, 0, 0); PG8_LDB(B1, 0, 1); PG8_SCHED; PG8_LDA(At, 0, 0); PG8_STAGE(PG8_SA(1, 1), a1 + hstep, voffA);
+            PG8_LDB(B0, 0, 0); PG8_LDB(B1, 0, 1); PG8_SCHED; PG8_LDA(At, 0, 0); PG8_STAGE(PG8_SA(1, 1), a1 + hstepA, voffA);
             PG8_WAIT_V(8); PG8_WAIT_L(0); PG8_BAR; PG8_MMA(0, 0, At, B0); PG8_MMA(0, 1, At, B1); PG8_BAR; PG8_SCHED;
             PG8_LDA(At, 0, 1); PG8_STAGE(PG8_SB(0, 0), b2, voffB); PG8_STAGE(PG8_SB(0, 1), b2 + hstep, voffB); PG8_STAGE(PG8_SA(0, 0), a2, voffA);
             PG8_WAIT_V(8); PG8_WAIT_L(0); PG8_BAR; PG8_MMA(1, 0, At, B0); PG8_MMA(1, 1, At, B1); PG8_BAR; PG8_SCHED;
-            PG8_LDB(B0, 1, 0); PG8_LDB(B1, 1, 1); PG8_SCHED; PG8_LDA(At, 1, 0); PG8_STAGE(PG8_SA(0, 1), a2 + hstep, voffA);
+            PG8_LDB(B0, 1, 0); PG8_LDB(B1, 1, 1); PG8_SCHED; PG8_LDA(At, 1, 0); PG8_STAGE(PG8_SA(0, 1), a2 + hstepA, voffA);
             PG8_WAIT_V(8); PG8_WAIT_L(0); PG8_BAR; PG8_MMA(0, 0, At, B0); PG8_MMA(0, 1, At, B1); PG8_BAR; PG8_SCHED;
             PG8_LDA(At, 1, 1); PG8_STAGE(PG8_SB(1, 0), b3, voffB); PG8_STAGE(PG8_SB(1, 1), b3 + hstep, voffB); PG8_STAGE(PG8_SA(1, 0), a3, voffA);
             PG8_WAIT_V(8); PG8_WAIT_L(0); PG8_BAR; PG8_MMA(1, 0, At, B0); PG8_MMA(1, 1, At, B1); PG8_BAR; PG8_SCHED;
             } else {
-            PG8_LDB(B0, 0, 0); PG8_SCHED; PG8_LDA(At, 0, 0); PG8_STAGE(PG8_SA(1, 1), a1 + hstep, voffA);
+            PG8_LDB(B0, 0, 0); PG8_SCHED; PG8_LDA(At, 0, 0); PG8_STAGE(PG8_SA(1, 1), a1 + hstepA, voffA);
             PG8_WAIT_L(8); PG8_BAR; PG8_WAIT_L(0); PG8_MMA(0, 0, At, B0); PG8_BAR; PG8_SCHED;
             PG8_LDB(B1, 0, 1); PG8_STAGE(PG8_SB(0, 0), b2, voffB);
             PG8_BAR; PG8_WAIT_L(0); PG8_MMA(0, 1, At, B1); PG8_BAR;
@@ -209,7 +212,7 @@
             PG8_BAR; PG8_WAIT_L(0); PG8_MMA(1, 0, At, B0); PG8_BAR; PG8_SCHED;
             PG8_STAGE(PG8_SB(0, 1), b2 + hstep, voffB);
             PG8_WAIT_V(6); PG8_BAR; PG8_MMA(1, 1, At, B1); PG8_BAR;
-            PG8_LDB(B0, 1, 0); PG8_SCHED; PG8_LDA(At, 1, 0); PG8_STAGE(PG8_SA(0, 1), a2 + hstep, voffA);
+            PG8_LDB(B0, 1, 0); PG8_SCHED; PG8_LDA(At, 1, 0); PG8_STAGE(PG8_SA(0, 1), a2 + hstepA, voffA);
             PG8_WAIT_L(8); PG8_BAR; PG8_WAIT_L(0); PG8_MMA(0, 0, At, B0); PG8_BAR; PG8_SCHED;
             PG8_LDB(B1, 1, 1); PG8_STAGE(PG8_SB(1, 0), b3, voffB);
             PG8_BAR; PG8_WAIT_L(0); PG8_MMA(0, 1, At, B1); PG8_BAR;
@@ -409,15 +412,18 @@
     for (int unit = sg_l(blockIdx.x); unit < 256; unit += G) {
         const int g = unit >> 2, qtr = unit & 3;
         __syncthreads();
-        { const u32x4* src = (const u32x4*)(ws + WS_TAB + (size_t)g * TAB_STRIDE + 16384); u32x4* dst = (u32x4*)smem;
-          for (int e = tid; e < 4096; e += 512) dst[e] = src[e]; }
+        { const u32x4* src = (const u32x4*)(ws + WS_TAB + (size_t)g * TAB_STRIDE + 16384); u32x4* dst = (u32x4*)smem; u32x4 tr[8];
+#pragma unroll
+          for (int i = 0; i < 8; ++i) tr[i] = src[tid + i * 512];
+#pragma unroll
+          for (int i = 0; i < 8; ++i) dst[tid + i * 512] = tr[i]; }
         __syncthreads();
 #pragma unroll 1
         for (int nt = 0; nt < 2; ++nt) {
             const int chunk0 = qtr * 256 + wave * 32 + nt * 16, n = lane & 15;
             bf16x8 B[8];
 #pragma unroll
-            for (int ks = 0; ks < 8; ++ks) B[ks] = *(const bf16x8*)(U + (size_t)((chunk0 + n) * 16 + ks * 2 + (lane >> 5)) * DM + g * 16 + ((lane >> 4) & 1) * 8);
+            for (int ks = 0; ks < 8; ++ks) B[ks] = *(const bf16x8*)(U + ((size_t)g * L + (chunk0 + n) * 16 + ks * 2 + (lane >> 5)) * 16 + ((lane >> 4) & 1) * 8);
 #pragma unroll
             for (int mt = 0; mt < 8; ++mt) {
                 f32x4 acc = {0.f, 0.f, 0.f, 0.f};
@@ -467,9 +473,15 @@
         const int g = unit >> 2, qtr = unit & 3;
         __syncthreads();
         { const u32x4* srcF = (const u32x4*)(ws + WS_TAB + (size_t)g * TAB_STRIDE); u32x4* dst = (u32x4*)smem;
-          for (int e = tid; e < 1024; e += 512) dst[e] = srcF[e];
-          const u32x4* srcC = (const u32x4*)(ws + WS_TAB + (size_t)g * TAB_STRIDE + 16384 + 65536);
-          for (int e = tid; e < 4096; e += 512) dst[1024 + e] = srcC[e]; }
+          const u32x4* srcC = (const u32x4*)(ws + WS_TAB + (size_t)g * TAB_STRIDE + 16384 + 65536); u32x4 tr[10];
+#pragma unroll
+          for (int i = 0; i < 2; ++i) tr[i] = srcF[tid + i * 512];
+#pragma unroll
+          for (int i = 0; i < 8; ++i) tr[2 + i] = srcC[tid + i * 512];
+#pragma unroll
+          for (int i = 0; i < 2; ++i) dst[tid + i * 512] = tr[i];
+#pragma unroll
+          for (int i = 0; i < 8; ++i) dst[1024 + tid + i * 512] = tr[2 + i]; }
         __syncthreads();
         const unsigned char* Fl = smem; const unsigned char* Wl = smem + 16384;
         const int n = lane & 15, cq = (lane >> 4) * 4;
@@ -479,7 +491,7 @@
             const int chunk = qtr * 256 + wave * 32 + nt * 16 + n;
             bf16x8 Bu[8], Bs[4];
 #pragma unroll
-            for (int ks = 0; ks < 8; ++ks) Bu[ks] = *(const bf16x8*)(U + (size_t)(chunk * 16 + ks * 2 + (lane >> 5)) * DM + g * 16 + ((lane >> 4) & 1) * 8);
+            for (int ks = 0; ks < 8; ++ks) Bu[ks] = *(const bf16x8*)(U + ((size_t)g * L + chunk * 16 + ks * 2 + (lane >> 5)) * 16 + ((lane >> 4) & 1) * 8);
 #pragma unroll
             for (int kk = 0; kk < 4; ++kk) Bs[kk] = *(const bf16x8*)(SIN + ((size_t)chunk * 64 + g) * 128 + kk * 32 + (lane >> 4) * 8);
 #pragma unroll
@@ -489,7 +501,7 @@
                 for (int i = 0; i <= t / 2; ++i) { const bf16x8 A = *(const bf16x8*)(Fl + (t - 2 * i) * 1024 + lane * 16); acc = MFMA16(A, Bu[i], acc); }
 #pragma unroll
                 for (int kk = 0; kk < 4; ++kk) { const bf16x8 A = *(const bf16x8*)(Wl + (t * 4 + kk) * 1024 + lane * 16); acc = MFMA16(A, Bs[kk], acc); }
-                const size_t off = (size_t)(chunk * 16 + t) * DM + g * 16 + cq;
+                const size_t off = ((size_t)g * L + chunk * 16 + t) * 16 + cq;
                 const u32x2 uv = *(const u32x2*)(U + off);
                 const float y0 = gelu_tanh(acc[0] + dv[0] * bflo(uv.x)), y1 = gelu_tanh(acc[1] + dv[1] * bfhi(uv.x));
                 const float y2 = gelu_tanh(acc[2] + dv[2] * bflo(uv.y)), y3 = gelu_tanh(acc[3] + dv[3] * bfhi(uv.y));
@@ -662,28 +674,45 @@
 
 __device__ __forceinline__ void load_kv(const bf16_t* QKVZ, int h, int n, unsigned char* smem) {
     const int tid = tid_l();
-    for (int e = tid; e < 4096; e += 512) {
-        const int key = e >> 4, pc = e & 15;
-        *(u32x4*)(smem + key * KL_STRIDE + pc * 16) = *(const u32x4*)(QKVZ + (size_t)(n * 256 + key) * QK_STRIDE + 1024 + h * 128 + pc * 8);
-    }
-    for (int e = tid; e < 4096; e += 512) {
-        const int d = e >> 5, pc = e & 31, key0 = pc * 8;
-        const u32x4 v = *(const u32x4*)(QKVZ + (size_t)(n * 256 + 2 * d + (key0 >> 7)) * QK_STRIDE + 2048 + h * 128 + (key0 & 127));
+    u32x4 kr[8], vr[8];
+#pragma unroll
+    for (int i = 0; i < 8; ++i) { const int e = tid + i * 512, key = e >> 4, pc = e & 15;
+        kr[i] = *(const u32x4*)(QKVZ + (size_t)(n * 256 + key) * QK_STRIDE + 1024 + h * 128 + pc * 8); }
+#pragma unroll
+    for (int i = 0; i < 8; ++i) { const int e = tid + i * 512, d = e >> 5, pc = e & 31, key0 = pc * 8;
+        vr[i] = *(const u32x4*)(QKVZ + (size_t)(n * 256 + 2 * d + (key0 >> 7)) * QK_STRIDE + 2048 + h * 128 + (key0 & 127)); }
+#pragma unroll
+    for (int i = 0; i < 8; ++i) { const int e = tid + i * 512, key = e >> 4, pc = e & 15; *(u32x4*)(smem + key * KL_STRIDE + pc * 16) = kr[i]; }
+#pragma unroll
+    for (int i = 0; i < 8; ++i) { const int e = tid + i * 512, d = e >> 5, pc = e & 31;
         u32x2* dst = (u32x2*)(smem + VT_OFF + d * VL_STRIDE + pc * 16);
-        dst[0] = (u32x2){v.x, v.y}; dst[1] = (u32x2){v.z, v.w};
-    }
+        dst[0] = (u32x2){vr[i].x, vr[i].y}; dst[1] = (u32x2){vr[i].z, vr[i].w}; }
 }
 __device__ __forceinline__ void attn_core(const unsigned char* smem, const bf16x8 (&qf)[8], int nkt, int mask_kt, int qidx, float c1, float c2, f32x16 (&O)[4], float& lsum) {
     const int lane = tid_l() & 63, r = lane & 31, hh = lane >> 5;
+    const unsigned char* kbase = smem + r * KL_STRIDE + hh * 16;
+    const unsigned char* vbase = smem + VT_OFF + r * VL_STRIDE + hh * 8;
+    bf16x8 Kf[8];
+#pragma unroll
+    for (int kk = 0; kk < 8; ++kk) Kf[kk] = *(const bf16x8*)(kbase + kk * 32);
     for (int kt = 0; kt < nkt; ++kt) {
         f32x16 S;
 #pragma unroll
         for (int i = 0; i < 16; ++i) S[i] = 0.f;
 #pragma unroll
-        for (int kk = 0; kk < 8; ++kk) { const bf16x8 A = *(const bf16x8*)(smem + (kt * 32 + r) * KL_STRIDE + (kk * 16 + hh * 8) * 2); S = MFMA32(A, qf[kk], S); }
+        for (int kk = 0; kk < 8; ++kk) S = MFMA32(Kf[kk], qf[kk], S);
+        s16x4 Vl[2][4], Vh[2][4];
+#pragma unroll
+        for (int s = 0; s < 2; ++s)
+#pragma unroll
+            for (int dt = 0; dt < 4; ++dt) { const unsigned char* vp = vbase + dt * 32 * VL_STRIDE + (kt * 32 + 16 * s) * 2; Vl[s][dt] = *(const s16x4*)vp; Vh[s][dt] = *(const s16x4*)(vp + 16); }
+        { const int ktn = kt + 1 < nkt ? kt + 1 : kt;
+#pragma unroll
+          for (int kk = 0; kk < 8; ++kk) Kf[kk] = *(const bf16x8*)(kbase + ktn * 32 * KL_STRIDE + kk * 32); }
+        asm volatile("" ::: "memory");
         float p[16];
 #pragma unroll
-        for (int i = 0; i < 16; ++i) { p[i] = exp2f(S[i] * c1 - c2);
+        for (int i = 0; i < 16; ++i) { p[i] = __builtin_amdgcn_exp2f(S[i] * c1 - c2);
             if (kt == mask_kt) { const int key = kt * 32 + (i & 3) + 8 * (i >> 2) + 4 * hh; if (key > qidx) p[i] = 0.f; }
             lsum += p[i]; }
 #pragma unroll
@@ -692,9 +721,7 @@
             const bf16x8 pa = __builtin_bit_cast(bf16x8, pw);
 #pragma unroll
             for (int dt = 0; dt < 4; ++dt) {
-                const unsigned char* vp = smem + VT_OFF + (dt * 32 + r) * VL_STRIDE + (kt * 32 + 16 * s + 4 * hh) * 2;
-                const s16x4 lo = *(const s16x4*)vp, hi = *(const s16x4*)(vp + 16);
-                const bf16x8 Bv = __builtin_shufflevector(lo, hi, 0, 1, 2, 3, 4, 5, 6, 7);
+                const bf16x8 Bv = __builtin_shufflevector(Vl[s][dt], Vh[s][dt], 0, 1, 2, 3, 4, 5, 6, 7);
                 O[dt] = MFMA32(pa, Bv, O[dt]);
             }
         }
@@ -907,7 +934,7 @@
         const int j = layer >> 1;
         if ((layer & 1) == 0) {
             REP(1) if (PH(1)) { pg8::Gemm g{layer == 0 ? XN : (bf16_t*)(ws + WS_Y2), Wb, L, 2048, 1024}; pg8::StaticOrder S; S.init(L, 2048, sg_l(gridDim.x), sg_l(blockIdx.x));
-              pg8::EpiStore E{(bf16_t*)(ws + WS_U), 1024, 1024, (size_t)(WS_Z - WS_U) / 2, (const float*)(ws + WS_ROWSQ)};
+              pg8::EpiStore E{(bf16_t*)(ws + WS_U), 1024, 1024, (size_t)(WS_Z - WS_U) / 2, (const float*)(ws + WS_ROWSQ), 1};
               pg8::gemm_phase<pg8::EpiStore, pg8::StaticOrder, true, true>(lds, g, S, E); }
             xcd_barrier(xbar);
             REP(2) if (PH(2)) ssm_s1(a, smem);
@@ -918,7 +945,7 @@
             xcd_barrier(xbar);
             REP(5) if (PH(5)) { pg8::Gemm g{(const bf16_t*)(ws + WS_YG), Wb + 2048 * 1024, L, 1024, 1024}; pg8::StaticOrder S; S.init(L, 1024, sg_l(gridDim.x), sg_l(blockIdx.x));
               pg8::EpiGlu E{(const bf16_t*)(ws + WS_YG), (const bf16_t*)(ws + WS_Z), a->in[12] + j * 1024, (bf16_t*)(ws + WS_Y2)};
-              pg8::gemm_phase<pg8::EpiGlu, pg8::StaticOrder, true, true>(lds, g, S, E); }
+              pg8::gemm_phase<pg8::EpiGlu, pg8::StaticOrder, true, true, true>(lds, g, S, E); }
             xcd_barrier(xbar);
             REP(6) if (PH(6)) { pg8::Gemm g{(const bf16_t*)(ws + WS_Y2), Wb + 3072 * 1024, L, 1024, 1024}; pg8::StaticOrder S; S.init(L, 1024, sg_l(gridDim.x), sg_l(blockIdx.x));
               pg8::EpiRes E{layer == 0 ? a->in[0] : (const float*)a->out, a->out, layer < 3 ? XN : (bf16_t*)nullptr, (float*)(ws + WS_ROWSQ)};
@@ -926,7 +953,7 @@
             xcd_barrier(xbar);
         } else {
             REP(7) if (PH(7)) { pg8::Gemm g{XN, Wb, L, 4096, 1024}; pg8::StaticOrder S; S.init(L, 4096, sg_l(gridDim.x), sg_l(blockIdx.x));
-              pg8::EpiStore E{(bf16_t*)(ws + WS_BIG), 4096, 0, 0, (const float*)(ws + WS_ROWSQ)};
+              pg8::EpiStore E{(bf16_t*)(ws + WS_BIG), 4096, 0, 0, (const float*)(ws + WS_ROWSQ), 0};
               pg8::gemm_phase<pg8::EpiStore, pg8::StaticOrder, true, true>(lds, g, S, E); }
             xcd_barrier(xbar);
             REP(8) if (PH(8)) attn_a1(a, j, smem, sg_l(_r == 0 && ((REP_MASK >> 8) & 1)));
```

Result: faster. 1.566 ms (-9.5%).
